# Performance work log

Measured on AMD Instinct MI355X. Metric: run time of the kernel, lower is better.

## Reference

```python
"""Hybrid streaming-encoder trunk: 4 interleaved layers with sandwich RMSNorm.

Even layers use a short gated convolution mixer (LFM2 style). Odd layers use a chunked
gMLP spatial-gating mixer. Every layer also has a 4-head cross-attention into 256 memory
tokens. Each layer's single combined input projection is partitioned into
[mixer paths | memory-attention queries | SiLU gate]. The mixer output and the memory
read are concatenated, multiplied by SiLU(gate), passed through one output projection,
post-normed, and added to the residual.

Inputs:  x (BATCH, SEQ, D_MODEL), mem (BATCH, 256, D_MODEL), plus the parameters.
Output:  (BATCH, SEQ, D_MODEL)
"""
import jax, jax.numpy as jnp
from jax import lax

D_MODEL = 4096
BATCH = 1
SEQ = 16384
DEPTH = 4

N_MIXERS = 2
N_MEM = 256
MIX_WIDTH = D_MODEL
MEM_HEADS = 4
MEM_WIDTH = MIX_WIDTH // 4
MEM_HEAD_DIM = MEM_WIDTH // MEM_HEADS
BRANCH_WIDTH = MIX_WIDTH - MEM_WIDTH
CONV_WIDTH = 3
GMLP_BLOCK = 128
GMLP_GROUPS = 8
GMLP_GROUP_DIM = BRANCH_WIDTH // GMLP_GROUPS
CONV_IN_WIDTH = 3 * BRANCH_WIDTH + MEM_WIDTH + MIX_WIDTH
GMLP_IN_WIDTH = 2 * BRANCH_WIDTH + MEM_WIDTH + MIX_WIDTH
N_CONV_LAYERS = (DEPTH + 1) // 2
N_GMLP_LAYERS = DEPTH // 2
RMS_EPS = 1e-6
LN_EPS = 1e-5


def rms_norm(x, g):
    xf = x.astype(jnp.float32)
    y = xf * lax.rsqrt(jnp.mean(xf * xf, axis=-1, keepdims=True) + RMS_EPS)
    return (y * g.astype(jnp.float32)).astype(x.dtype)


def layer_norm(x, g, b):
    xf = x.astype(jnp.float32)
    mu = jnp.mean(xf, axis=-1, keepdims=True)
    xc = xf - mu
    y = xc * lax.rsqrt(jnp.mean(xc * xc, axis=-1, keepdims=True) + LN_EPS)
    return (y * g.astype(jnp.float32) + b.astype(jnp.float32)).astype(x.dtype)


def memory_attention(q, mem, mem_g, w_kv):
    b, s, _ = q.shape
    m = mem.shape[1]
    kv = rms_norm(mem, mem_g) @ w_kv
    k, v = jnp.split(kv, 2, axis=-1)
    q = q.reshape(b, s, MEM_HEADS, MEM_HEAD_DIM)
    k = k.reshape(b, m, MEM_HEADS, MEM_HEAD_DIM)
    v = v.reshape(b, m, MEM_HEADS, MEM_HEAD_DIM)
    scores = jnp.einsum('bshd,bmhd->bhsm', q, k).astype(jnp.float32) * (MEM_HEAD_DIM ** -0.5)
    p = jax.nn.softmax(scores, axis=-1).astype(v.dtype)
    o = jnp.einsum('bhsm,bmhd->bshd', p, v)
    return o.reshape(b, s, MEM_WIDTH)


def causal_short_conv(h, w):
    s = h.shape[1]
    hp = jnp.pad(h, ((0, 0), (CONV_WIDTH - 1, 0), (0, 0)))
    out = hp[:, 0:s] * w[0]
    for k in range(1, CONV_WIDTH):
        out = out + hp[:, k:k + s] * w[k]
    return out


def conv_branch(paths, w_conv):
    b_gate, c_gate, h = jnp.split(paths, 3, axis=-1)
    return b_gate * causal_short_conv(c_gate * h, w_conv)


def gmlp_branch(paths, ln_g, ln_b, w_s, b_s):
    z = jax.nn.gelu(paths)
    u, v = jnp.split(z, 2, axis=-1)
    v = layer_norm(v, ln_g, ln_b)
    b, s, _ = v.shape
    n_blocks = s // GMLP_BLOCK
    v = v.reshape(b, n_blocks, GMLP_BLOCK, GMLP_GROUPS, GMLP_GROUP_DIM)
    mask = jnp.tril(jnp.ones((GMLP_BLOCK, GMLP_BLOCK), dtype=bool))
    w = jnp.where(mask[None], w_s, jnp.zeros_like(w_s))
    f = jnp.einsum('gts,bnsgd->bntgd', w, v) + jnp.transpose(b_s)[None, None, :, :, None]
    return u * f.reshape(b, s, BRANCH_WIDTH)


def setup_inputs(seed: int = 0) -> dict:
    key = jax.random.key(seed)
    ks = jax.random.split(key, 16)
    f32 = jnp.float32
    x = jax.random.normal(ks[0], (BATCH, SEQ, D_MODEL), f32)
    mem = jax.random.normal(ks[1], (BATCH, N_MEM, D_MODEL), f32)
    pre_norm_g = 1.0 + 0.1 * jax.random.normal(ks[2], (DEPTH, D_MODEL), f32)
    post_norm_g = 1.0 + 0.1 * jax.random.normal(ks[3], (DEPTH, D_MODEL), f32)
    mem_norm_g = 1.0 + 0.1 * jax.random.normal(ks[4], (DEPTH, D_MODEL), f32)
    w_mem_kv = jax.random.normal(ks[5], (DEPTH, D_MODEL, 2 * MEM_WIDTH), f32) * D_MODEL ** -0.5
    w_out = jax.random.normal(ks[6], (DEPTH, MIX_WIDTH, D_MODEL), f32) * MIX_WIDTH ** -0.5
    conv_w_in = jax.random.normal(ks[7], (N_CONV_LAYERS, D_MODEL, CONV_IN_WIDTH), f32) * D_MODEL ** -0.5
    conv_w = jax.random.normal(ks[8], (N_CONV_LAYERS, CONV_WIDTH, BRANCH_WIDTH), f32) * CONV_WIDTH ** -0.5
    gmlp_w_in = jax.random.normal(ks[9], (N_GMLP_LAYERS, D_MODEL, GMLP_IN_WIDTH), f32) * D_MODEL ** -0.5
    gmlp_ln_g = 1.0 + 0.1 * jax.random.normal(ks[10], (N_GMLP_LAYERS, BRANCH_WIDTH), f32)
    gmlp_ln_b = 0.02 * jax.random.normal(ks[11], (N_GMLP_LAYERS, BRANCH_WIDTH), f32)
    gmlp_w_s = jax.random.normal(ks[12], (N_GMLP_LAYERS, GMLP_GROUPS, GMLP_BLOCK, GMLP_BLOCK), f32) * GMLP_BLOCK ** -0.5
    gmlp_b_s = 1.0 + 0.1 * jax.random.normal(ks[13], (N_GMLP_LAYERS, GMLP_GROUPS, GMLP_BLOCK), f32)
    return {"x": x, "mem": mem, "pre_norm_g": pre_norm_g, "post_norm_g": post_norm_g,
            "mem_norm_g": mem_norm_g, "w_mem_kv": w_mem_kv, "w_out": w_out,
            "conv_w_in": conv_w_in, "conv_w": conv_w, "gmlp_w_in": gmlp_w_in,
            "gmlp_ln_g": gmlp_ln_g, "gmlp_ln_b": gmlp_ln_b, "gmlp_w_s": gmlp_w_s,
            "gmlp_b_s": gmlp_b_s}


def reference(x, mem, pre_norm_g, post_norm_g, mem_norm_g, w_mem_kv, w_out,
              conv_w_in, conv_w, gmlp_w_in, gmlp_ln_g, gmlp_ln_b, gmlp_w_s, gmlp_b_s):
    for i in range(DEPTH):
        h = rms_norm(x, pre_norm_g[i])
        j = i // N_MIXERS
        if i % N_MIXERS == 0:
            proj = h @ conv_w_in[j]
            paths, q, z = jnp.split(proj, [3 * BRANCH_WIDTH, 3 * BRANCH_WIDTH + MEM_WIDTH], axis=-1)
            branch = conv_branch(paths, conv_w[j])
        else:
            proj = h @ gmlp_w_in[j]
            paths, q, z = jnp.split(proj, [2 * BRANCH_WIDTH, 2 * BRANCH_WIDTH + MEM_WIDTH], axis=-1)
            branch = gmlp_branch(paths, gmlp_ln_g[j], gmlp_ln_b[j], gmlp_w_s[j], gmlp_b_s[j])
        mem_out = memory_attention(q, mem, mem_norm_g[i], w_mem_kv[i])
        y = jnp.concatenate([branch, mem_out], axis=-1) * jax.nn.silu(z)
        y = y @ w_out[i]
        x = x + rms_norm(y, post_norm_g[i])
    return x
```

## Files before the change

### kernel.hip

```cpp
#include <hip/hip_runtime.h>
#include <cstdio>
#include <cstdint>
namespace pg8 {
#define PG8_LAS __attribute__((address_space(3)))
typedef unsigned short bf16_t;
typedef short bf16x8 __attribute__((ext_vector_type(8)));
typedef float f32x4 __attribute__((ext_vector_type(4)));
typedef unsigned u32x4 __attribute__((ext_vector_type(4)));
constexpr int BM = 256, BK = 64, HALF = 128, HTB = HALF * BK * 2  , STAGE_BYTES = 8 * HTB, NXCD = 8, WGM = 8;

__host__ __device__ __forceinline__ int lds_byte(int r, int c) { const int st = (r >> 4) * 2 + (c >> 5), rr = r & 15, cc = c & 31, ob = rr * 64 + cc * 2; return st * 1024 + (ob ^ (((ob >> 9) & 1) << 5)); }
__host__ __device__ __forceinline__ void stage_rc(int b, int& R, int& C) { const int st = b / 1024, sb = b % 1024, swz = sb ^ (((sb >> 9) & 1) << 5); R = (st >> 1) * 16 + swz / 64; C = (st & 1) * 32 + (swz % 64) / 2; }
__host__ __device__ __forceinline__ int perm32(int rho) { const int n = rho >> 4, i = rho & 15; return 8 * (i >> 2) + 4 * n + (i & 3); }

struct Unit { int pm, pn; };
struct Gemm { const bf16_t* A; const bf16_t* Bt; int M, N, K; };

struct StaticOrder {
    int nM, nN, nwg, G, c;
    __host__ __device__ void init(int M, int N, int G_, int c_) { nM = M / BM; nN = N / BM; nwg = nM * nN; G = G_; c = c_; }
    __host__ __device__ bool next(int i, Unit& u) const {
        const long L = (long)i * G + c; if (L >= nwg) return false;
        int wgid = (int)L; { const int q = nwg / NXCD, r = nwg % NXCD, xcd = wgid % NXCD, off = wgid / NXCD; wgid = (xcd < r ? xcd * (q + 1) : r * (q + 1) + (xcd - r) * q) + off; }
        const int nig = WGM * nN, gid = wgid / nig, fm = gid * WGM, gsz = (nM - fm) < WGM ? (nM - fm) : WGM;
        u.pm = fm + ((wgid % nig) % gsz); u.pn = (wgid % nig) / gsz; return true;
    }
    __device__ __forceinline__ void a_ready(const Unit&) const {}
    __device__ __forceinline__ void done(const Unit&) const {}
};


__device__ __forceinline__ unsigned cvt_pk_bf16(float lo, float hi) { unsigned r; asm("v_cvt_pk_bf16_f32 %0, %1, %2" : "=v"(r) : "v"(lo), "v"(hi)); return r; }
__device__ __forceinline__ float silu_f(float z) { return z * __builtin_amdgcn_rcpf(1.0f + __builtin_amdgcn_exp2f(-1.44269504f * z)); }
__device__ __forceinline__ float gelu_f(float x) { const float u = x * (0.7978845608f + 0.0356774081f * x * x); return x * __builtin_amdgcn_rcpf(1.0f + __builtin_amdgcn_exp2f(-2.88539008f * u)); }
__device__ __forceinline__ unsigned short f2bf1(float f) { unsigned u = __builtin_bit_cast(unsigned, f); return (unsigned short)((u + 0x7fffu + ((u >> 16) & 1u)) >> 16); }

struct EpiProj {
    static constexpr bool PERM = false, AFTER_DRAIN = false;
    bf16_t* base; const float* rstd; float* vst; int gm;
    static constexpr size_t OFF_A2 = (size_t)48 << 20, OFF_Q = (size_t)96 << 20, OFF_SZ = (size_t)112 << 20;
    __device__ __forceinline__ void operator()(const f32x4 (&acc)[2][2][4][2], const Unit& u, int wr, int wc, int fr, int fq) const {
        asm volatile("" : "+v"(fr), "+v"(fq));
        const int pn = u.pn; int kind, p;
        if (gm == 0) { if (pn < 24) { kind = 0; p = pn; } else if (pn < 48) { kind = 1; p = pn - 24; } else if (pn < 52) { kind = 3; p = pn - 48; } else { kind = 4; p = pn - 52; } }
        else         { if (pn < 24) { kind = 2; p = pn; } else if (pn < 36) { kind = 5; p = pn - 24; } else if (pn < 40) { kind = 3; p = pn - 36; } else { kind = 4; p = pn - 40; } }
        const int row0 = u.pm * BM + wr * 64 + fr;
        if (kind <= 2) {
            bf16_t* O = base + ((kind == 1) ? OFF_A2 : (size_t)0); const int col0 = 128 * p + 32 * wc + 8 * fq;
#pragma unroll
            for (int ai = 0; ai < 2; ++ai)
#pragma unroll
                for (int m = 0; m < 4; ++m) { const int r = row0 + ai * HALF + m * 16; const float rs = rstd[r];
                    f32x4 o[2];
#pragma unroll
                    for (int n = 0; n < 2; ++n) { const f32x4 a = acc[ai][0][m][n] * rs, b = acc[ai][1][m][n] * rs;
#pragma unroll
                        for (int j = 0; j < 4; ++j) o[n][j] = (kind == 0) ? a[j] * silu_f(b[j]) : (kind == 1) ? a[j] * b[j] : gelu_f(a[j]) * silu_f(b[j]); }
                    u32x4 w; w.x = cvt_pk_bf16(o[0][0], o[0][1]); w.y = cvt_pk_bf16(o[0][2], o[0][3]); w.z = cvt_pk_bf16(o[1][0], o[1][1]); w.w = cvt_pk_bf16(o[1][2], o[1][3]);
                    *(u32x4*)(O + (size_t)r * 3072 + col0) = w; }
        } else {
            bf16_t* O = base + ((kind == 3) ? OFF_Q : (kind == 4) ? OFF_SZ : OFF_A2); const int ldo = (kind == 5) ? 3072 : 1024; const int col0 = 256 * p + 32 * wc + 8 * fq;
#pragma unroll
            for (int ai = 0; ai < 2; ++ai)
#pragma unroll
                for (int m = 0; m < 4; ++m) { const int r = row0 + ai * HALF + m * 16; const float rs = rstd[r]; float s1 = 0.f, s2 = 0.f;
#pragma unroll
                    for (int bj = 0; bj < 2; ++bj) { f32x4 o[2];
#pragma unroll
                        for (int n = 0; n < 2; ++n) { const f32x4 a = acc[ai][bj][m][n] * rs;
#pragma unroll
                            for (int j = 0; j < 4; ++j) { const float v = (kind == 3) ? a[j] * 0.0625f : (kind == 4) ? silu_f(a[j]) : gelu_f(a[j]); o[n][j] = v; s1 += v; s2 += v * v; } }
                        u32x4 w; w.x = cvt_pk_bf16(o[0][0], o[0][1]); w.y = cvt_pk_bf16(o[0][2], o[0][3]); w.z = cvt_pk_bf16(o[1][0], o[1][1]); w.w = cvt_pk_bf16(o[1][2], o[1][3]);
                        *(u32x4*)(O + (size_t)r * ldo + col0 + bj * HALF) = w; }
                    if (kind == 5) { s1 += __shfl_xor(s1, 16); s1 += __shfl_xor(s1, 32); s2 += __shfl_xor(s2, 16); s2 += __shfl_xor(s2, 32);
                        if (fq == 0) { float* q = vst + ((size_t)r * 48 + p * 4 + wc) * 2; q[0] = s1; q[1] = s2; } } }
        }
    }
};
struct EpiOut {
    static constexpr bool PERM = false, AFTER_DRAIN = false;
    bf16_t* YO; float* yss;
    __device__ __forceinline__ void operator()(const f32x4 (&acc)[2][2][4][2], const Unit& u, int wr, int wc, int fr, int fq) const {
        asm volatile("" : "+v"(fr), "+v"(fq));
        const int row0 = u.pm * BM + wr * 64 + fr, col0 = 256 * u.pn + 32 * wc + 8 * fq;
#pragma unroll
        for (int ai = 0; ai < 2; ++ai)
#pragma unroll
            for (int m = 0; m < 4; ++m) { const int r = row0 + ai * HALF + m * 16; float ss = 0.f;
#pragma unroll
                for (int bj = 0; bj < 2; ++bj) { const f32x4 a = acc[ai][bj][m][0], b = acc[ai][bj][m][1];
                    ss += (a[0] * a[0] + a[1] * a[1]) + (a[2] * a[2] + a[3] * a[3]) + (b[0] * b[0] + b[1] * b[1]) + (b[2] * b[2] + b[3] * b[3]);
                    u32x4 w; w.x = cvt_pk_bf16(a[0], a[1]); w.y = cvt_pk_bf16(a[2], a[3]); w.z = cvt_pk_bf16(b[0], b[1]); w.w = cvt_pk_bf16(b[2], b[3]);
                    *(u32x4*)(YO + (size_t)r * 4096 + col0 + bj * HALF) = w; }
                ss += __shfl_xor(ss, 16); ss += __shfl_xor(ss, 32);
                if (fq == 0) yss[(size_t)r * 64 + u.pn * 4 + wc] = ss; }
    }
};
struct EpiKV {
    static constexpr bool PERM = false, AFTER_DRAIN = false;
    bf16_t* KV; const float* rstdm;
    __device__ __forceinline__ void operator()(const f32x4 (&acc)[2][2][4][2], const Unit& u, int wr, int wc, int fr, int fq) const {
        asm volatile("" : "+v"(fr), "+v"(fq));
        const int l = u.pn >> 3, t = u.pn & 7; bf16_t* base = KV + (size_t)l * (2 * 256 * 1024); const int row0 = wr * 64 + fr;
#pragma unroll
        for (int ai = 0; ai < 2; ++ai)
#pragma unroll
            for (int m = 0; m < 4; ++m) { const int r = row0 + ai * HALF + m * 16; const float rs = rstdm[r];
#pragma unroll
                for (int bj = 0; bj < 2; ++bj) { const f32x4 a = acc[ai][bj][m][0] * rs, b = acc[ai][bj][m][1] * rs;
                    if (t < 4) { u32x4 w; w.x = cvt_pk_bf16(a[0], a[1]); w.y = cvt_pk_bf16(a[2], a[3]); w.z = cvt_pk_bf16(b[0], b[1]); w.w = cvt_pk_bf16(b[2], b[3]);
                        *(u32x4*)(base + (size_t)r * 1024 + 256 * t + bj * HALF + 32 * wc + 8 * fq) = w; }
                    else { bf16_t* vt = base + 256 * 1024 + (size_t)(256 * (t - 4) + bj * HALF + 32 * wc + 8 * fq) * 256 + r;
#pragma unroll
                        for (int j = 0; j < 4; ++j) { vt[(size_t)j * 256] = f2bf1(a[j]); vt[(size_t)(4 + j) * 256] = f2bf1(b[j]); } } } }
    }
};
template <class Epi, class Sched, bool ALIGN_EPI = false, bool SP2 = false>
__device__ __forceinline__ void gemm_phase(PG8_LAS unsigned char* lds, const Gemm g, const Sched& S, const Epi& E) {
    int tid_ = threadIdx.x; asm volatile("" : "+v"(tid_));
    const int tid = tid_, wid = __builtin_amdgcn_readfirstlane(tid >> 6), lane = tid & 63, wr = wid >> 2, wc = wid & 3, fr = lane & 15, fq = lane >> 4;
    const int K = g.K, nt = K / BK;
    unsigned voffA[2], voffB[2];
#pragma unroll
    for (int i = 0; i < 2; ++i) { int R, C; stage_rc(tid * 16 + i * 8192, R, C); const int Rb = Epi::PERM ? ((R & ~31) + perm32(R & 31)) : R;
        voffA[i] = (unsigned)(R * K + C) * 2u; voffB[i] = (unsigned)(Rb * K + C) * 2u; }
    const size_t kstep = (size_t)(BK * 2);
    const size_t hstep = (size_t)HALF * K * 2;
    const size_t tstep = 2 * hstep;
    const unsigned ldsw = (unsigned)wid * 1024u;
    const int aoff = lds_byte(wr * 64 + fr, fq * 8), boff = lds_byte(wc * 32 + fr, fq * 8);
#define PG8_SA(b, h) (((b) * 2 + (h)) * HTB)
#define PG8_SB(b, h) ((4 + (b) * 2 + (h)) * HTB)
#define PG8_STAGE(bufoff, gbase, voff) do { _Pragma("unroll") for (int _i = 0; _i < 2; ++_i) \
        __builtin_amdgcn_global_load_lds((const unsigned*)((const char*)(gbase) + (voff)[_i]), (PG8_LAS unsigned*)(lds + (bufoff) + ldsw + _i * 8192), 16, 0, 0); } while (0)
#define PG8_LDA(dst, b, h) do { _Pragma("unroll") for (int m = 0; m < 4; ++m) _Pragma("unroll") for (int k = 0; k < 2; ++k) dst[m][k] = *(const PG8_LAS bf16x8*)(lds + PG8_SA(b, h) + aoff + m * 2048 + k * 1024); } while (0)
#define PG8_LDB(dst, b, h) do { _Pragma("unroll") for (int n = 0; n < 2; ++n) _Pragma("unroll") for (int k = 0; k < 2; ++k) dst[n][k] = *(const PG8_LAS bf16x8*)(lds + PG8_SB(b, h) + boff + n * 2048 + k * 1024); } while (0)
#define PG8_MMA(ai, bj, At, Bt) do { __builtin_amdgcn_s_setprio(1); _Pragma("unroll") for (int m = 0; m < 4; ++m) _Pragma("unroll") for (int n = 0; n < 2; ++n) _Pragma("unroll") for (int k = 0; k < 2; ++k) \
        acc[ai][bj][m][n] = __builtin_amdgcn_mfma_f32_16x16x32_bf16(Bt[n][k], At[m][k], acc[ai][bj][m][n], 0, 0, 0); __builtin_amdgcn_s_setprio(0); } while (0)
#define PG8_WAIT_V(n) asm volatile("s_waitcnt vmcnt(" #n ")" ::: "memory")
#define PG8_WAIT_L(n) asm volatile("s_waitcnt lgkmcnt(" #n ")" ::: "memory")
#define PG8_BAR __builtin_amdgcn_s_barrier()
#define PG8_SCHED __builtin_amdgcn_sched_barrier(0)
    Unit cur, nxt; int ui = 0;
    if (!S.next(0, cur)) return;
    f32x4 acc[2][2][4][2];
#pragma unroll
    for (int a = 0; a < 2; ++a)
#pragma unroll
        for (int b = 0; b < 2; ++b)
#pragma unroll
            for (int m = 0; m < 4; ++m)
#pragma unroll
                for (int n = 0; n < 2; ++n) acc[a][b][m][n] = (f32x4){0.f, 0.f, 0.f, 0.f};
    bf16x8 At[4][2], B0[2][2], B1[2][2];
    const char* cA = (const char*)g.A + (size_t)cur.pm * tstep; const char* cB = (const char*)g.Bt + (size_t)cur.pn * tstep;
    S.a_ready(cur);
    if constexpr (SP2) {
        PG8_STAGE(PG8_SB(0, 0), cB, voffB); PG8_STAGE(PG8_SB(0, 1), cB + hstep, voffB); PG8_STAGE(PG8_SA(0, 0), cA, voffA); PG8_STAGE(PG8_SA(0, 1), cA + hstep, voffA);
        if (wr == 1) PG8_BAR;
        PG8_WAIT_V(2); PG8_BAR;
        PG8_STAGE(PG8_SB(1, 0), cB + kstep, voffB); PG8_STAGE(PG8_SA(1, 0), cA + kstep, voffA); PG8_STAGE(PG8_SB(1, 1), cB + hstep + kstep, voffB);
        PG8_WAIT_V(6); PG8_BAR;
    } else {
        PG8_STAGE(PG8_SB(0, 0), cB, voffB); PG8_STAGE(PG8_SA(0, 0), cA, voffA); PG8_STAGE(PG8_SB(0, 1), cB + hstep, voffB); PG8_STAGE(PG8_SA(0, 1), cA + hstep, voffA);
        if (wr == 1) PG8_BAR;
        PG8_WAIT_V(4); PG8_BAR;
        PG8_STAGE(PG8_SB(1, 0), cB + kstep, voffB); PG8_STAGE(PG8_SA(1, 0), cA + kstep, voffA); PG8_STAGE(PG8_SB(1, 1), cB + hstep + kstep, voffB);
        PG8_WAIT_V(6); PG8_BAR;
    }
    for (;;) {
        const bool has_next = S.next(ui + 1, nxt);
        const char* nA = has_next ? (const char*)g.A + (size_t)nxt.pm * tstep : cA; const char* nB = has_next ? (const char*)g.Bt + (size_t)nxt.pn * tstep : cB;
        for (int t = 0; t < nt; t += 2) {
            const bool last = (t == nt - 2);
            const char* a1 = cA + (size_t)(t + 1) * kstep;
            const char* a2 = last ? nA : cA + (size_t)(t + 2) * kstep; const char* b2 = last ? nB : cB + (size_t)(t + 2) * kstep;
            const char* a3 = a2 + kstep; const char* b3 = b2 + kstep;
            if (last && has_next) S.a_ready(nxt);
            if constexpr (SP2) {
            PG8_LDB(B0, 0, 0); PG8_LDB(B1, 0, 1); PG8_SCHED; PG8_LDA(At, 0, 0); PG8_STAGE(PG8_SA(1, 1), a1 + hstep, voffA);
            PG8_WAIT_V(8); PG8_WAIT_L(0); PG8_BAR; PG8_MMA(0, 0, At, B0); PG8_MMA(0, 1, At, B1); PG8_BAR; PG8_SCHED;
            PG8_LDA(At, 0, 1); PG8_STAGE(PG8_SB(0, 0), b2, voffB); PG8_STAGE(PG8_SB(0, 1), b2 + hstep, voffB); PG8_STAGE(PG8_SA(0, 0), a2, voffA);
            PG8_WAIT_V(8); PG8_WAIT_L(0); PG8_BAR; PG8_MMA(1, 0, At, B0); PG8_MMA(1, 1, At, B1); PG8_BAR; PG8_SCHED;
            PG8_LDB(B0, 1, 0); PG8_LDB(B1, 1, 1); PG8_SCHED; PG8_LDA(At, 1, 0); PG8_STAGE(PG8_SA(0, 1), a2 + hstep, voffA);
            PG8_WAIT_V(8); PG8_WAIT_L(0); PG8_BAR; PG8_MMA(0, 0, At, B0); PG8_MMA(0, 1, At, B1); PG8_BAR; PG8_SCHED;
            PG8_LDA(At, 1, 1); PG8_STAGE(PG8_SB(1, 0), b3, voffB); PG8_STAGE(PG8_SB(1, 1), b3 + hstep, voffB); PG8_STAGE(PG8_SA(1, 0), a3, voffA);
            PG8_WAIT_V(8); PG8_WAIT_L(0); PG8_BAR; PG8_MMA(1, 0, At, B0); PG8_MMA(1, 1, At, B1); PG8_BAR; PG8_SCHED;
            } else {
            PG8_LDB(B0, 0, 0); PG8_SCHED; PG8_LDA(At, 0, 0); PG8_STAGE(PG8_SA(1, 1), a1 + hstep, voffA);
            PG8_WAIT_L(8); PG8_BAR; PG8_WAIT_L(0); PG8_MMA(0, 0, At, B0); PG8_BAR; PG8_SCHED;
            PG8_LDB(B1, 0, 1); PG8_STAGE(PG8_SB(0, 0), b2, voffB);
            PG8_BAR; PG8_WAIT_L(0); PG8_MMA(0, 1, At, B1); PG8_BAR;
            PG8_LDA(At, 0, 1); PG8_STAGE(PG8_SA(0, 0), a2, voffA);
            PG8_BAR; PG8_WAIT_L(0); PG8_MMA(1, 0, At, B0); PG8_BAR; PG8_SCHED;
            PG8_STAGE(PG8_SB(0, 1), b2 + hstep, voffB);
            PG8_WAIT_V(6); PG8_BAR; PG8_MMA(1, 1, At, B1); PG8_BAR;
            PG8_LDB(B0, 1, 0); PG8_SCHED; PG8_LDA(At, 1, 0); PG8_STAGE(PG8_SA(0, 1), a2 + hstep, voffA);
            PG8_WAIT_L(8); PG8_BAR; PG8_WAIT_L(0); PG8_MMA(0, 0, At, B0); PG8_BAR; PG8_SCHED;
            PG8_LDB(B1, 1, 1); PG8_STAGE(PG8_SB(1, 0), b3, voffB);
            PG8_BAR; PG8_WAIT_L(0); PG8_MMA(0, 1, At, B1); PG8_BAR;
            PG8_LDA(At, 1, 1); PG8_STAGE(PG8_SA(1, 0), a3, voffA);
            PG8_BAR; PG8_WAIT_L(0); PG8_MMA(1, 0, At, B0); PG8_BAR; PG8_SCHED;
            PG8_STAGE(PG8_SB(1, 1), b3 + hstep, voffB);
            PG8_WAIT_V(6); PG8_BAR; PG8_MMA(1, 1, At, B1); PG8_BAR;
            }
        }
        if constexpr (ALIGN_EPI) { if (wr == 0) PG8_BAR; }
        if constexpr (!Epi::AFTER_DRAIN) { E(acc, cur, wr, wc, fr, fq); S.done(cur); }
        if (!has_next) break;
#pragma unroll
        for (int a = 0; a < 2; ++a)
#pragma unroll
            for (int b = 0; b < 2; ++b)
#pragma unroll
                for (int m = 0; m < 4; ++m)
#pragma unroll
                    for (int n = 0; n < 2; ++n) acc[a][b][m][n] = (f32x4){0.f, 0.f, 0.f, 0.f};
        cur = nxt; cA = nA; cB = nB; ++ui;
        if constexpr (ALIGN_EPI) { if (wr == 1) PG8_BAR; }
    }
    PG8_WAIT_V(0);
    if constexpr (!ALIGN_EPI) { if (wr == 0) PG8_BAR; }
    PG8_BAR;
    if constexpr (Epi::AFTER_DRAIN) { E.fused(acc, cur, wr, wc, fr, fq, lds, wid, lane); S.done(cur); }
#undef PG8_SA
#undef PG8_SB
#undef PG8_STAGE
#undef PG8_LDA
#undef PG8_LDB
#undef PG8_MMA
#undef PG8_WAIT_V
#undef PG8_WAIT_L
#undef PG8_BAR
#undef PG8_SCHED
}
}

constexpr int SEQ = 16384, DM = 4096, DEPTH = 4, NMEM = 256, BRW = 3072, MEMW = 1024, NHEAD = 4, HDIM = 256;
constexpr int NIN_CONV = 14336, NIN_GMLP = 11264, NKV = 2048;
constexpr float RMS_EPS = 1e-6f, LNORM_EPS = 1e-5f;
constexpr int NWAVES = 8;
#ifndef MK_ONE_LAUNCH
#define MK_ONE_LAUNCH 1
#endif
constexpr int NPHASE = 2 + 4 * DEPTH;

constexpr size_t MiB = 1u << 20;
constexpr size_t WS_CTL = 0, CTL_ZERO_BYTES = 1 * MiB;
constexpr size_t WS_WIN = 2 * MiB;
constexpr size_t WIN_OFF0 = 0, WIN_OFF1 = 112 * MiB, WIN_OFF2 = 200 * MiB, WIN_OFF3 = 312 * MiB;
constexpr size_t WS_WOUT = WS_WIN + 400 * MiB;
constexpr size_t WS_WKV = WS_WOUT + 128 * MiB;
constexpr size_t WS_MEMB = WS_WKV + 64 * MiB;
constexpr size_t WS_KV = WS_MEMB + 2 * MiB;
constexpr size_t WS_XB = WS_KV + 4 * MiB;
constexpr size_t WS_A1 = WS_XB + 128 * MiB;
constexpr size_t WS_A2 = WS_A1 + 96 * MiB;
constexpr size_t WS_Q = WS_A2 + 96 * MiB;
constexpr size_t WS_SZ = WS_Q + 32 * MiB;
constexpr size_t WS_Y = WS_SZ + 32 * MiB;
constexpr size_t WS_YO = WS_Y + 128 * MiB;
constexpr size_t WS_RSTD = WS_YO + 128 * MiB;
constexpr size_t WS_RSTDM = WS_RSTD + 1 * MiB;
constexpr size_t WS_VST = WS_RSTDM + 1 * MiB;
constexpr size_t WS_YSS = WS_VST + 6 * MiB;
constexpr size_t WS_END = WS_YSS + 4 * MiB;
static_assert(WS_A2 - WS_A1 == 2 * pg8::EpiProj::OFF_A2 && WS_Q - WS_A1 == 2 * pg8::EpiProj::OFF_Q && WS_SZ - WS_A1 == 2 * pg8::EpiProj::OFF_SZ, "EpiProj output offsets");
constexpr int CW_BAR = 4096;

constexpr int RING_BYTES = 131072;
constexpr int LDS_BYTES = 147456;
constexpr int MISC_OFF = LDS_BYTES - 128;

#define GAS __attribute__((address_space(1)))
#define LAS __attribute__((address_space(3)))
typedef unsigned short bf16;
typedef unsigned v4u __attribute__((ext_vector_type(4)));
typedef unsigned v2u __attribute__((ext_vector_type(2)));
typedef float f32x4 __attribute__((ext_vector_type(4)));
typedef short bf16x8 __attribute__((ext_vector_type(8)));
#define LDS_WAIT() asm volatile("s_waitcnt lgkmcnt(0)" ::: "memory")
__device__ __forceinline__ unsigned f2bf(float f) { unsigned u = __builtin_bit_cast(unsigned, f); return (u + 0x7fffu + ((u >> 16) & 1u)) >> 16; }
__device__ __forceinline__ unsigned pk2(float lo, float hi) { return pg8::cvt_pk_bf16(lo, hi); }
__device__ __forceinline__ float bflo(unsigned w) { return __builtin_bit_cast(float, w << 16); }
__device__ __forceinline__ float bfhi(unsigned w) { return __builtin_bit_cast(float, w & 0xffff0000u); }
__device__ __forceinline__ float wave_sum(float v) {
#pragma unroll
    for (int o = 1; o < 64; o <<= 1) v += __shfl_xor(v, o);
    return v;
}

#define XB_TMO      128
#define XB_XCNT(j)  (256  + 64 * (j))
#define XB_XSUB(j)  (1280 + 64 * (j))
#define XB_XGEN(j)  (2304 + 64 * (j))
#define XB_TOP      3328
#define XB_TOPGEN   3392
#define XCD_BAR_WORDS 3456
#define XB_SPIN_CAP (1u << 18)

__device__ __forceinline__ unsigned xb_ld(unsigned* p)              { return __hip_atomic_load(p, __ATOMIC_RELAXED, __HIP_MEMORY_SCOPE_AGENT); }
__device__ __forceinline__ unsigned xb_add(unsigned* p, unsigned v) { return __hip_atomic_fetch_add(p, v, __ATOMIC_RELAXED, __HIP_MEMORY_SCOPE_AGENT); }
__device__ __forceinline__ unsigned xb_xcc_id() { return (unsigned)__builtin_amdgcn_s_getreg((3 << 11) | 20) & 0xFu; }
#define XB_SPIN(cond, bar) do { unsigned _sp = 0; while (cond) { __builtin_amdgcn_s_sleep(1); \
    if ((++_sp & 255u) == 0u) { if (xb_ld(&(bar)[XB_TMO])) break; if (_sp > XB_SPIN_CAP) { atomicAdd(&(bar)[XB_TMO], 1u); break; } } } } while (0)

struct XcdBarrier {
    unsigned* bar; unsigned x;
    volatile LAS unsigned* st;
};
__device__ __forceinline__ XcdBarrier xcd_barrier_post(unsigned* bar, volatile LAS unsigned* st) {
    XcdBarrier b; b.bar = bar; b.x = xb_xcc_id(); b.st = st;
    if (threadIdx.x == 0) (void)xb_add(&bar[XB_XCNT(b.x)], 1u);
    return b;
}
__device__ __forceinline__ void xcd_barrier_complete(unsigned* bar, unsigned x, unsigned& nloc, unsigned& nx) {
    const unsigned G = gridDim.x * gridDim.y * gridDim.z;
    unsigned sum, cnt, mine, sp = 0u;
    for (;;) {
        sum = 0u; cnt = 0u; mine = 0u;
#pragma unroll
        for (unsigned j = 0; j < 16; ++j) { const unsigned c = xb_ld(&bar[XB_XCNT(j)]); sum += c; cnt += (c > 0u) ? 1u : 0u; mine = (j == x) ? c : mine; }
        if (sum == G) break;
        __builtin_amdgcn_s_sleep(1);
        if ((++sp & 255u) == 0u) { if (xb_ld(&bar[XB_TMO])) break; if (sp > XB_SPIN_CAP) { atomicAdd(&bar[XB_TMO], 1u); break; } }
    }
    nloc = mine > 0u ? mine : 1u; nx = cnt > 0u ? cnt : 1u;
}
__device__ __forceinline__ void xcd_barrier(const XcdBarrier& b) {
    asm volatile("s_waitcnt vmcnt(0)" ::: "memory");
    __syncthreads();
    if (threadIdx.x == 0) {
        unsigned* bar = b.bar;
        __builtin_amdgcn_s_waitcnt(0);
        unsigned nloc = b.st[0], nx = b.st[1];
        if (nloc == 0u) { xcd_barrier_complete(bar, b.x, nloc, nx); b.st[0] = nloc; b.st[1] = nx; }
        const unsigned old = xb_add(&bar[XB_XSUB(b.x)], 1u);
        const unsigned gen = old / nloc;
        if (old + 1u == (gen + 1u) * nloc) {
            __builtin_amdgcn_fence(__ATOMIC_RELEASE, "agent");
            asm volatile("s_waitcnt vmcnt(0)" ::: "memory");
            const unsigned og = xb_add(&bar[XB_TOP], 1u);
            const unsigned tg = og / nx;
            if (og + 1u == (tg + 1u) * nx) xb_add(&bar[XB_TOPGEN], 1u);
            else XB_SPIN(xb_ld(&bar[XB_TOPGEN]) == tg, bar);
            __builtin_amdgcn_fence(__ATOMIC_ACQUIRE, "agent");
            xb_add(&bar[XB_XGEN(b.x)], 1u);
            asm volatile("s_waitcnt vmcnt(0)" ::: "memory");
        } else {
            XB_SPIN(xb_ld(&bar[XB_XGEN(b.x)]) == gen, bar);
            __builtin_amdgcn_fence(__ATOMIC_ACQUIRE, "agent");
            asm volatile("s_waitcnt vmcnt(0)" ::: "memory");
        }
    }
    __syncthreads();
}

__device__ __forceinline__ int src32_conv(int gi) { const int pn = gi >> 3, bj = (gi >> 2) & 1, wc = gi & 3;
    if (pn < 24) return (bj ? 10240 : 0) + 128 * pn + 32 * wc;
    if (pn < 48) return (bj ? 6144 : 3072) + 128 * (pn - 24) + 32 * wc;
    if (pn < 52) return 9216 + 256 * (pn - 48) + 128 * bj + 32 * wc;
    return 13312 + 256 * (pn - 52) + 128 * bj + 32 * wc; }
__device__ __forceinline__ int src32_gmlp(int gi) { const int pn = gi >> 3, bj = (gi >> 2) & 1, wc = gi & 3;
    if (pn < 24) return (bj ? 7168 : 0) + 128 * pn + 32 * wc;
    if (pn < 36) return 3072 + 256 * (pn - 24) + 128 * bj + 32 * wc;
    if (pn < 40) return 6144 + 256 * (pn - 36) + 128 * bj + 32 * wc;
    return 10240 + 256 * (pn - 40) + 128 * bj + 32 * wc; }
__device__ __forceinline__ void cvt_item(const float* W, int N, int src32, const float* gk, bf16* WT, int slot0, int k0, LAS float* scr, int lane) {
#pragma unroll 8
    for (int i = 0; i < 32; ++i) { const int kk = 2 * i + (lane >> 5); scr[kk * 33 + (lane & 31)] = W[(size_t)(k0 + kk) * N + src32 + (lane & 31)]; }
    const int c = lane & 7;
    f32x4 g0 = (f32x4){1.f, 1.f, 1.f, 1.f}, g1 = g0;
    if (gk) { g0 = *(const f32x4*)(gk + k0 + 8 * c); g1 = *(const f32x4*)(gk + k0 + 8 * c + 4); }
    LDS_WAIT(); asm volatile("" ::: "memory");
#pragma unroll
    for (int j = 0; j < 4; ++j) { const int n = (lane >> 3) + 8 * j; const LAS float* s = scr + (8 * c) * 33 + pg8::perm32(n);
        v4u o; o.x = pk2(s[0 * 33] * g0[0], s[1 * 33] * g0[1]); o.y = pk2(s[2 * 33] * g0[2], s[3 * 33] * g0[3]); o.z = pk2(s[4 * 33] * g1[0], s[5 * 33] * g1[1]); o.w = pk2(s[6 * 33] * g1[2], s[7 * 33] * g1[3]);
        *(v4u*)(WT + (size_t)(slot0 + n) * DM + k0 + 8 * c) = o; }
    LDS_WAIT(); asm volatile("" ::: "memory");
}
__device__ __forceinline__ void row_to_bf16(const float* xr, bf16* orow, float* rstd_out, int lane) {
    float ss = 0.f;
#pragma unroll
    for (int i = 0; i < 8; ++i) { const int col = 512 * i + 8 * lane; const f32x4 a = *(const f32x4*)(xr + col), b = *(const f32x4*)(xr + col + 4);
        ss += (a[0] * a[0] + a[1] * a[1]) + (a[2] * a[2] + a[3] * a[3]) + (b[0] * b[0] + b[1] * b[1]) + (b[2] * b[2] + b[3] * b[3]);
        v4u o; o.x = pk2(a[0], a[1]); o.y = pk2(a[2], a[3]); o.z = pk2(b[0], b[1]); o.w = pk2(b[2], b[3]); *(v4u*)(orow + col) = o; }
    ss = wave_sum(ss);
    if (lane == 0) *rstd_out = 1.0f / sqrtf(ss * (1.0f / DM) + RMS_EPS);
}

struct Args { const float* in[14]; float* out; unsigned char* ws; int ph_lo, ph_hi; };

__device__ __forceinline__ void p0_convert(const Args& a, unsigned char* ws, LAS unsigned char* lds, int gw, int NGW, int wave, int lane) {
    LAS float* scr = (LAS float*)(lds + wave * 16384);
    const float* x = a.in[0]; const float* mem = a.in[1]; const float* pre_g = a.in[2]; const float* mem_g = a.in[4];
    const float* w_kv = a.in[5]; const float* w_out = a.in[6]; const float* conv_w_in = a.in[7]; const float* gmlp_w_in = a.in[9];
    constexpr int I_KV = 64 * (NKV / 32), I_OUT = 64 * (DM / 32), I_CONV = 64 * (NIN_CONV / 32), I_GMLP = 64 * (NIN_GMLP / 32);
    constexpr int NITEMS = 4 * I_KV + 4 * I_OUT + 2 * I_CONV + 2 * I_GMLP;
    for (int it = gw; it < NITEMS; it += NGW) {
        int r = it; const float* W; const float* gk; bf16* WT; int N, ng, type;
        if (r < 4 * I_KV) { const int l = r / I_KV; r -= l * I_KV; W = w_kv + (size_t)l * DM * NKV; N = NKV; ng = NKV / 32; type = 2; gk = mem_g + l * DM; WT = (bf16*)(ws + WS_WKV) + (size_t)l * NKV * DM; }
        else { r -= 4 * I_KV;
            if (r < 4 * I_OUT) { const int l = r / I_OUT; r -= l * I_OUT; W = w_out + (size_t)l * DM * DM; N = DM; ng = DM / 32; type = 2; gk = nullptr; WT = (bf16*)(ws + WS_WOUT) + (size_t)l * DM * DM; }
            else { r -= 4 * I_OUT;
                if (r < 2 * I_CONV) { const int j = r / I_CONV; r -= j * I_CONV; W = conv_w_in + (size_t)j * DM * NIN_CONV; N = NIN_CONV; ng = NIN_CONV / 32; type = 0; gk = pre_g + (2 * j) * DM; WT = (bf16*)(ws + WS_WIN + (j ? WIN_OFF2 : WIN_OFF0)); }
                else { r -= 2 * I_CONV; const int j = r / I_GMLP; r -= j * I_GMLP; W = gmlp_w_in + (size_t)j * DM * NIN_GMLP; N = NIN_GMLP; ng = NIN_GMLP / 32; type = 1; gk = pre_g + (2 * j + 1) * DM; WT = (bf16*)(ws + WS_WIN + (j ? WIN_OFF3 : WIN_OFF1)); } } }
        const int kb = r / ng, gi = r - kb * ng;
        const int s32 = (type == 0) ? src32_conv(gi) : (type == 1) ? src32_gmlp(gi) : 32 * gi;
        cvt_item(W, N, s32, gk, WT, 32 * gi, 64 * kb, scr, lane);
    }
    for (int m = gw; m < SEQ; m += NGW) row_to_bf16(x + (size_t)m * DM, (bf16*)(ws + WS_XB) + (size_t)m * DM, (float*)(ws + WS_RSTD) + m, lane);
    for (int m = gw; m < NMEM; m += NGW) row_to_bf16(mem + (size_t)m * DM, (bf16*)(ws + WS_MEMB) + (size_t)m * DM, (float*)(ws + WS_RSTDM) + m, lane);
}

__device__ __forceinline__ void attn_task(const bf16* Q, const bf16* SZ, const bf16* Kl, const bf16* VTl, bf16* Y, int t0, int h, int lane) {
    const int fr = lane & 15, fq = lane >> 4;
    bf16x8 qf[8];
    const bf16* qp = Q + (size_t)(t0 + fr) * MEMW + HDIM * h + 8 * fq;
#pragma unroll
    for (int ks = 0; ks < 8; ++ks) qf[ks] = *(const bf16x8*)(qp + 32 * ks);
    f32x4 s[16];
    const bf16* kp = Kl + (size_t)fr * MEMW + HDIM * h + 8 * fq;
#pragma unroll
    for (int mb = 0; mb < 16; ++mb) { f32x4 acc = (f32x4){0.f, 0.f, 0.f, 0.f};
#pragma unroll
        for (int ks = 0; ks < 8; ++ks) { const bf16x8 kf = *(const bf16x8*)(kp + (size_t)mb * 16 * MEMW + 32 * ks); acc = __builtin_amdgcn_mfma_f32_16x16x32_bf16(kf, qf[ks], acc, 0, 0, 0); }
        s[mb] = acc; }
    float mx = s[0][0];
#pragma unroll
    for (int mb = 0; mb < 16; ++mb)
#pragma unroll
        for (int j = 0; j < 4; ++j) mx = fmaxf(mx, s[mb][j]);
    mx = fmaxf(mx, __shfl_xor(mx, 16)); mx = fmaxf(mx, __shfl_xor(mx, 32));
    float sum = 0.f; const float mxl = mx * 1.44269504f;
#pragma unroll
    for (int mb = 0; mb < 16; ++mb)
#pragma unroll
        for (int j = 0; j < 4; ++j) { const float p = __builtin_amdgcn_exp2f(s[mb][j] * 1.44269504f - mxl); s[mb][j] = p; sum += p; }
    sum += __shfl_xor(sum, 16); sum += __shfl_xor(sum, 32);
    const float inv = 1.0f / sum;
    bf16x8 pf[8];
#pragma unroll
    for (int ks2 = 0; ks2 < 8; ++ks2) { v4u w; w.x = pk2(s[2 * ks2][0], s[2 * ks2][1]); w.y = pk2(s[2 * ks2][2], s[2 * ks2][3]); w.z = pk2(s[2 * ks2 + 1][0], s[2 * ks2 + 1][1]); w.w = pk2(s[2 * ks2 + 1][2], s[2 * ks2 + 1][3]);
        pf[ks2] = __builtin_bit_cast(bf16x8, w); }
    const bf16* vp = VTl + (size_t)(HDIM * h + 8 * (fr >> 2) + (fr & 3)) * NMEM + 4 * fq;
    const bf16* szp = SZ + (size_t)(t0 + fr) * MEMW + HDIM * h + 8 * fq;
    bf16* yp = Y + (size_t)(t0 + fr) * DM + BRW + HDIM * h + 8 * fq;
#pragma unroll
    for (int db2 = 0; db2 < 8; ++db2) { f32x4 o0 = (f32x4){0.f, 0.f, 0.f, 0.f}, o1 = o0;
#pragma unroll
        for (int ks2 = 0; ks2 < 8; ++ks2) { const bf16* v0 = vp + (size_t)(32 * db2) * NMEM + 32 * ks2; const bf16* v1 = v0 + 4 * NMEM;
            v4u a0, a1; const v2u x0 = *(const v2u*)v0, x1 = *(const v2u*)(v0 + 16), y0 = *(const v2u*)v1, y1 = *(const v2u*)(v1 + 16);
            a0.x = x0.x; a0.y = x0.y; a0.z = x1.x; a0.w = x1.y; a1.x = y0.x; a1.y = y0.y; a1.z = y1.x; a1.w = y1.y;
            o0 = __builtin_amdgcn_mfma_f32_16x16x32_bf16(__builtin_bit_cast(bf16x8, a0), pf[ks2], o0, 0, 0, 0);
            o1 = __builtin_amdgcn_mfma_f32_16x16x32_bf16(__builtin_bit_cast(bf16x8, a1), pf[ks2], o1, 0, 0, 0); }
        const v4u z = *(const v4u*)(szp + 32 * db2);
        v4u w; w.x = pk2(o0[0] * inv * bflo(z.x), o0[1] * inv * bfhi(z.x)); w.y = pk2(o0[2] * inv * bflo(z.y), o0[3] * inv * bfhi(z.y));
        w.z = pk2(o1[0] * inv * bflo(z.z), o1[1] * inv * bfhi(z.z)); w.w = pk2(o1[2] * inv * bflo(z.w), o1[3] * inv * bfhi(z.w));
        *(v4u*)(yp + 32 * db2) = w; }
}

__device__ __forceinline__ void conv_task(const bf16* GZ, const bf16* CH, const float* cw  , bf16* Y, int task, int lane) {
    const int rsx = task / 6, cs = task - rsx * 6; const int t0 = 32 * rsx, c = 512 * cs + 8 * lane;
    float w0[8], w1[8], w2[8], p2[8], p1[8];
    { const f32x4 a = *(const f32x4*)(cw + c), b = *(const f32x4*)(cw + c + 4), d = *(const f32x4*)(cw + BRW + c), e = *(const f32x4*)(cw + BRW + c + 4), f = *(const f32x4*)(cw + 2 * BRW + c), g = *(const f32x4*)(cw + 2 * BRW + c + 4);
#pragma unroll
      for (int i = 0; i < 4; ++i) { w0[i] = a[i]; w0[4 + i] = b[i]; w1[i] = d[i]; w1[4 + i] = e[i]; w2[i] = f[i]; w2[4 + i] = g[i]; } }
    if (t0 >= 2) { const v4u u2 = *(const v4u*)(CH + (size_t)(t0 - 2) * BRW + c), u1 = *(const v4u*)(CH + (size_t)(t0 - 1) * BRW + c);
        p2[0] = bflo(u2.x); p2[1] = bfhi(u2.x); p2[2] = bflo(u2.y); p2[3] = bfhi(u2.y); p2[4] = bflo(u2.z); p2[5] = bfhi(u2.z); p2[6] = bflo(u2.w); p2[7] = bfhi(u2.w);
        p1[0] = bflo(u1.x); p1[1] = bfhi(u1.x); p1[2] = bflo(u1.y); p1[3] = bfhi(u1.y); p1[4] = bflo(u1.z); p1[5] = bfhi(u1.z); p1[6] = bflo(u1.w); p1[7] = bfhi(u1.w); }
    else {
#pragma unroll
        for (int i = 0; i < 8; ++i) { p2[i] = 0.f; p1[i] = 0.f; } }
#pragma unroll 4
    for (int t = t0; t < t0 + 32; ++t) {
        const v4u uc = *(const v4u*)(CH + (size_t)t * BRW + c), ug = *(const v4u*)(GZ + (size_t)t * BRW + c);
        float cu[8], gz[8], o[8];
        cu[0] = bflo(uc.x); cu[1] = bfhi(uc.x); cu[2] = bflo(uc.y); cu[3] = bfhi(uc.y); cu[4] = bflo(uc.z); cu[5] = bfhi(uc.z); cu[6] = bflo(uc.w); cu[7] = bfhi(uc.w);
        gz[0] = bflo(ug.x); gz[1] = bfhi(ug.x); gz[2] = bflo(ug.y); gz[3] = bfhi(ug.y); gz[4] = bflo(ug.z); gz[5] = bfhi(ug.z); gz[6] = bflo(ug.w); gz[7] = bfhi(ug.w);
#pragma unroll
        for (int i = 0; i < 8; ++i) { o[i] = gz[i] * (w0[i] * p2[i] + w1[i] * p1[i] + w2[i] * cu[i]); p2[i] = p1[i]; p1[i] = cu[i]; }
        v4u w; w.x = pk2(o[0], o[1]); w.y = pk2(o[2], o[3]); w.z = pk2(o[4], o[5]); w.w = pk2(o[6], o[7]);
        *(v4u*)(Y + (size_t)t * DM + c) = w; }
}

constexpr int SP_LD = 136;
constexpr int SP_WL = 0, SP_VTL = 128 * SP_LD * 2, SP_MU = SP_VTL + 384 * SP_LD * 2, SP_RS = SP_MU + 512, SP_END = SP_RS + 512;
static_assert(SP_END <= MISC_OFF, "spatial LDS map");
__device__ __forceinline__ void spatial_unit(const bf16* VG, const bf16* UZ, const float* vst, const float* Wg, const float* bsg, const float* lng, const float* lnb, bf16* Y, int nb, int g, LAS unsigned char* lds, int tid) {
    LAS bf16* WL = (LAS bf16*)(lds + SP_WL); LAS bf16* VTL = (LAS bf16*)(lds + SP_VTL); LAS float* MU = (LAS float*)(lds + SP_MU); LAS float* RS = (LAS float*)(lds + SP_RS);
    const int lane = tid & 63, wave = __builtin_amdgcn_readfirstlane(tid >> 6), fr = lane & 15, fq = lane >> 4;
    if (tid < 128) { const float* q = vst + (size_t)(128 * nb + tid) * 96; float s1 = 0.f, s2 = 0.f;
#pragma unroll 8
        for (int k = 0; k < 48; ++k) { s1 += q[2 * k]; s2 += q[2 * k + 1]; }
        const float mu = s1 * (1.0f / BRW), var = s2 * (1.0f / BRW) - mu * mu; MU[tid] = mu; RS[tid] = 1.0f / sqrtf(var + LNORM_EPS); }
    { const int t = tid >> 2, s0 = (tid & 3) * 32;
#pragma unroll
        for (int q = 0; q < 4; ++q) { const int sb = s0 + 8 * q; const f32x4 a = *(const f32x4*)(Wg + t * 128 + sb), b = *(const f32x4*)(Wg + t * 128 + sb + 4);
            float v[8] = {a[0], a[1], a[2], a[3], b[0], b[1], b[2], b[3]};
#pragma unroll
            for (int e = 0; e < 8; ++e) v[e] = (sb + e <= t) ? v[e] : 0.f;
            v4u o; o.x = pk2(v[0], v[1]); o.y = pk2(v[2], v[3]); o.z = pk2(v[4], v[5]); o.w = pk2(v[6], v[7]);
            *(LAS v4u*)(WL + t * SP_LD + sb) = o; } }
    __syncthreads();
    { const int s = (lane & 31) + 32 * (wave & 3); const float mu = MU[s], rs = RS[s];
#pragma unroll 4
        for (int it = 0; it < 12; ++it) { const int c = 8 * ((lane >> 5) + 2 * (wave >> 2) + 4 * it);
            const v4u u = *(const v4u*)(VG + (size_t)(128 * nb + s) * BRW + 384 * g + c);
            const f32x4 g0 = *(const f32x4*)(lng + 384 * g + c), g1 = *(const f32x4*)(lng + 384 * g + c + 4), b0 = *(const f32x4*)(lnb + 384 * g + c), b1 = *(const f32x4*)(lnb + 384 * g + c + 4);
            float v[8] = {bflo(u.x), bfhi(u.x), bflo(u.y), bfhi(u.y), bflo(u.z), bfhi(u.z), bflo(u.w), bfhi(u.w)};
#pragma unroll
            for (int e = 0; e < 8; ++e) { const float gg = e < 4 ? g0[e & 3] : g1[e & 3], bb = e < 4 ? b0[e & 3] : b1[e & 3]; VTL[(c + e) * SP_LD + s] = (bf16)f2bf((v[e] - mu) * rs * gg + bb); } } }
    __syncthreads();
    const int th = wave >> 2, d0w = 96 * (wave & 3);
    f32x4 acc[4][3][2];
#pragma unroll
    for (int i = 0; i < 4; ++i)
#pragma unroll
        for (int dp = 0; dp < 3; ++dp) { acc[i][dp][0] = (f32x4){0.f, 0.f, 0.f, 0.f}; acc[i][dp][1] = (f32x4){0.f, 0.f, 0.f, 0.f}; }
#pragma unroll
    for (int i = 0; i < 4; ++i) { const int tb = th ? ((i == 0) ? 1 : (i == 1) ? 2 : (i == 2) ? 5 : 6) : ((i == 0) ? 0 : (i == 1) ? 3 : (i == 2) ? 4 : 7); const int kmax = tb >> 1;
#pragma unroll
        for (int ks = 0; ks < 4; ++ks) if (ks <= kmax) {
            const bf16x8 bw = *(const LAS bf16x8*)(WL + (16 * tb + fr) * SP_LD + 32 * ks + 8 * fq);
#pragma unroll
            for (int dp = 0; dp < 3; ++dp)
#pragma unroll
                for (int e = 0; e < 2; ++e) { const bf16x8 av = *(const LAS bf16x8*)(VTL + (d0w + 32 * dp + 8 * (fr >> 2) + 4 * e + (fr & 3)) * SP_LD + 32 * ks + 8 * fq);
                    acc[i][dp][e] = __builtin_amdgcn_mfma_f32_16x16x32_bf16(av, bw, acc[i][dp][e], 0, 0, 0); } } }
#pragma unroll
    for (int i = 0; i < 4; ++i) { const int tb = th ? ((i == 0) ? 1 : (i == 1) ? 2 : (i == 2) ? 5 : 6) : ((i == 0) ? 0 : (i == 1) ? 3 : (i == 2) ? 4 : 7);
        const int tl = 16 * tb + fr; const float bs = bsg[tl]; const size_t row = (size_t)(128 * nb + tl);
#pragma unroll
        for (int dp = 0; dp < 3; ++dp) { const int d = 384 * g + d0w + 32 * dp + 8 * fq; const v4u u = *(const v4u*)(UZ + row * BRW + d);
            const f32x4 f0 = acc[i][dp][0] + bs, f1 = acc[i][dp][1] + bs;
            v4u w; w.x = pk2(bflo(u.x) * f0[0], bfhi(u.x) * f0[1]); w.y = pk2(bflo(u.y) * f0[2], bfhi(u.y) * f0[3]); w.z = pk2(bflo(u.z) * f1[0], bfhi(u.z) * f1[1]); w.w = pk2(bflo(u.w) * f1[2], bfhi(u.w) * f1[3]);
            *(v4u*)(Y + row * DM + d) = w; } }
    __syncthreads();
}

__device__ __forceinline__ void p4_rows(const bf16* YO, const float* yss, const float* gpost, bf16* XB, float* rstd, float* out, bool last, int gw, int NGW, int lane) {
    for (int m = gw; m < SEQ; m += NGW) {
        const float tot = wave_sum(yss[(size_t)m * 64 + lane]); const float rsy = 1.0f / sqrtf(tot * (1.0f / DM) + RMS_EPS);
        float ss = 0.f;
#pragma unroll 2
        for (int i = 0; i < 8; ++i) { const int col = 512 * i + 8 * lane;
            const v4u yo = *(const v4u*)(YO + (size_t)m * DM + col), xb = *(const v4u*)(XB + (size_t)m * DM + col); const f32x4 g0 = *(const f32x4*)(gpost + col), g1 = *(const f32x4*)(gpost + col + 4);
            float xn[8];
            xn[0] = bflo(xb.x) + bflo(yo.x) * rsy * g0[0]; xn[1] = bfhi(xb.x) + bfhi(yo.x) * rsy * g0[1]; xn[2] = bflo(xb.y) + bflo(yo.y) * rsy * g0[2]; xn[3] = bfhi(xb.y) + bfhi(yo.y) * rsy * g0[3];
            xn[4] = bflo(xb.z) + bflo(yo.z) * rsy * g1[0]; xn[5] = bfhi(xb.z) + bfhi(yo.z) * rsy * g1[1]; xn[6] = bflo(xb.w) + bflo(yo.w) * rsy * g1[2]; xn[7] = bfhi(xb.w) + bfhi(yo.w) * rsy * g1[3];
#pragma unroll
            for (int e = 0; e < 8; ++e) ss += xn[e] * xn[e];
            if (last) { *(f32x4*)(out + (size_t)m * DM + col) = (f32x4){xn[0], xn[1], xn[2], xn[3]}; *(f32x4*)(out + (size_t)m * DM + col + 4) = (f32x4){xn[4], xn[5], xn[6], xn[7]}; }
            else { v4u w; w.x = pk2(xn[0], xn[1]); w.y = pk2(xn[2], xn[3]); w.z = pk2(xn[4], xn[5]); w.w = pk2(xn[6], xn[7]); *(v4u*)(XB + (size_t)m * DM + col) = w; } }
        if (!last) { ss = wave_sum(ss); if (lane == 0) rstd[m] = 1.0f / sqrtf(ss * (1.0f / DM) + RMS_EPS); }
    }
}

__global__ void __launch_bounds__(NWAVES * 64, 2) mk_fwd(Args args) {
    extern __shared__ __attribute__((aligned(16))) unsigned char lds_raw[];
    LAS unsigned char* lds = (LAS unsigned char*)lds_raw;
    const int G = gridDim.x, NGW = G * NWAVES;
    unsigned char* ws = args.ws;
    const int lo = args.ph_lo, hi = args.ph_hi;
    if (threadIdx.x < 32) ((LAS unsigned*)(lds + MISC_OFF))[threadIdx.x] = 0u;
    __syncthreads();
    XcdBarrier bar; bar.bar = (unsigned*)(ws + WS_CTL) + CW_BAR; bar.x = 0; bar.st = (volatile LAS unsigned*)(lds + MISC_OFF);
    if (hi - lo > 1) bar = xcd_barrier_post((unsigned*)(ws + WS_CTL) + CW_BAR, (volatile LAS unsigned*)(lds + MISC_OFF));
#define IN(k) (lo <= (k) && (k) < hi)
#define OPAQUE_IDS() int tid_ = threadIdx.x; asm volatile("" : "+v"(tid_)); const int tid = tid_, lane = tid & 63, wave = __builtin_amdgcn_readfirstlane(tid >> 6); int bx_ = blockIdx.x; asm volatile("" : "+s"(bx_)); const int gw = bx_ * NWAVES + wave; (void)gw; (void)lane
#define SEAM(k) do { if (IN(k) && IN((k) + 1)) xcd_barrier(bar); } while (0)

    bf16* const XB = (bf16*)(ws + WS_XB); bf16* const A1 = (bf16*)(ws + WS_A1); bf16* const A2 = (bf16*)(ws + WS_A2); bf16* const QB = (bf16*)(ws + WS_Q); bf16* const SZ = (bf16*)(ws + WS_SZ);
    bf16* const YB = (bf16*)(ws + WS_Y); bf16* const YO = (bf16*)(ws + WS_YO); bf16* const KVB = (bf16*)(ws + WS_KV);
    float* const RSTD = (float*)(ws + WS_RSTD); float* const RSTDM = (float*)(ws + WS_RSTDM); float* const VST = (float*)(ws + WS_VST); float* const YSS = (float*)(ws + WS_YSS);

    if (IN(0)) { OPAQUE_IDS(); p0_convert(args, ws, lds, gw, NGW, wave, lane); }
    SEAM(0);
    if (IN(1)) {
        pg8::Gemm g{(const bf16*)(ws + WS_MEMB), (const bf16*)(ws + WS_WKV), NMEM, DEPTH * NKV, DM}; pg8::StaticOrder S; S.init(NMEM, DEPTH * NKV, G, (int)blockIdx.x);
        pg8::EpiKV E{KVB, RSTDM};
        pg8::gemm_phase<pg8::EpiKV, pg8::StaticOrder, true, true>(lds, g, S, E);
    }
    SEAM(1);
    for (int L = 0; L < DEPTH; ++L) {
        const int k0 = 2 + 4 * L, gm = L & 1, jj = L >> 1;
        if (IN(k0)) {
            const size_t woff = (L == 0) ? WIN_OFF0 : (L == 1) ? WIN_OFF1 : (L == 2) ? WIN_OFF2 : WIN_OFF3; const int nin = gm ? NIN_GMLP : NIN_CONV;
            pg8::Gemm g{XB, (const bf16*)(ws + WS_WIN + woff), SEQ, nin, DM}; pg8::StaticOrder S; S.init(SEQ, nin, G, (int)blockIdx.x);
            pg8::EpiProj E{A1, RSTD, VST, gm};
            pg8::gemm_phase<pg8::EpiProj, pg8::StaticOrder, true, true>(lds, g, S, E);
        }
        SEAM(k0);
        if (IN(k0 + 1)) { OPAQUE_IDS();
            const bf16* Kl = KVB + (size_t)L * (2 * 256 * 1024); const bf16* VTl = Kl + 256 * 1024;
            if (gm) {
                const float* ws_w = args.in[12] + (size_t)jj * 8 * 128 * 128; const float* bs = args.in[13] + (size_t)jj * 8 * 128; const float* lng = args.in[10] + (size_t)jj * BRW; const float* lnb = args.in[11] + (size_t)jj * BRW;
                for (int un = bx_; un < 1024; un += G) { const int nb = un >> 3, gg = un & 7;
                    spatial_unit(A2, A1, VST, ws_w + (size_t)gg * 128 * 128, bs + gg * 128, lng, lnb, YB, nb, gg, lds, tid); }
            } else {
                const float* cw = args.in[8] + (size_t)jj * 3 * BRW;
                for (int task = gw; task < 512 * 6; task += NGW) conv_task(A1, A2, cw, YB, task, lane);
            }
            for (int task = gw; task < (SEQ / 16) * NHEAD; task += NGW) attn_task(QB, SZ, Kl, VTl, YB, 16 * (task >> 2), task & 3, lane);
        }
        SEAM(k0 + 1);
        if (IN(k0 + 2)) {
            pg8::Gemm g{YB, (const bf16*)(ws + WS_WOUT) + (size_t)L * DM * DM, SEQ, DM, DM}; pg8::StaticOrder S; S.init(SEQ, DM, G, (int)blockIdx.x);
            pg8::EpiOut E{YO, YSS};
            pg8::gemm_phase<pg8::EpiOut, pg8::StaticOrder, true, true>(lds, g, S, E);
        }
        SEAM(k0 + 2);
        if (IN(k0 + 3)) { OPAQUE_IDS(); p4_rows(YO, YSS, args.in[3] + (size_t)L * DM, XB, RSTD, args.out, L == DEPTH - 1, gw, NGW, lane); }
        if (L < DEPTH - 1) SEAM(k0 + 3);
    }
#undef IN
#undef SEAM
}

extern "C" void kernel_launch(void* const* d_in, const int* in_sizes, int n_in, void* d_out, int out_size, void* d_ws, size_t ws_size, hipStream_t stream) {
    static int grid = 0;
    if (grid == 0) {
        if (n_in != 14 || in_sizes[0] != SEQ * DM || out_size != SEQ * DM || ws_size < WS_END) { fprintf(stderr, "kernel_launch: unexpected shapes / workspace (n_in %d, in0 %d, out %d, ws %zu, need %zu); nothing launched\n", n_in, n_in > 0 ? in_sizes[0] : -1, out_size, ws_size, (size_t)WS_END); grid = -1; return; }
        int dev = 0, cus = 0, per_cu = 0;
        if (hipGetDevice(&dev) != hipSuccess || hipDeviceGetAttribute(&cus, hipDeviceAttributeMultiprocessorCount, dev) != hipSuccess) { grid = -1; return; }
        if (hipFuncSetAttribute((const void*)mk_fwd, hipFuncAttributeMaxDynamicSharedMemorySize, LDS_BYTES) != hipSuccess) { fprintf(stderr, "kernel_launch: hipFuncSetAttribute failed\n"); grid = -1; return; }
        if (hipOccupancyMaxActiveBlocksPerMultiprocessor(&per_cu, (const void*)mk_fwd, NWAVES * 64, LDS_BYTES) != hipSuccess || per_cu < 1) { fprintf(stderr, "kernel_launch: occupancy query says %d\n", per_cu); }
        (void)hipGetLastError();
        grid = cus;
    }
    if (grid < 0) return;
    if (hipMemsetAsync((char*)d_ws + WS_CTL, 0, CTL_ZERO_BYTES, stream) != hipSuccess) return;
    Args a{};
    for (int i = 0; i < 14; ++i) a.in[i] = (const float*)d_in[i];
    a.out = (float*)d_out; a.ws = (unsigned char*)d_ws;
#if MK_ONE_LAUNCH
    a.ph_lo = 0; a.ph_hi = NPHASE;
    hipLaunchKernelGGL(mk_fwd, dim3(grid), dim3(NWAVES * 64), LDS_BYTES, stream, a);
#else
    for (int k = 0; k < NPHASE; ++k) { a.ph_lo = k; a.ph_hi = k + 1; hipLaunchKernelGGL(mk_fwd, dim3(grid), dim3(NWAVES * 64), LDS_BYTES, stream, a); }
#endif
}
```

Before: 9.053 ms.

## Pre-normalize activations into bf16 buffer and restructure memory attention with LDS-staged K/V

The RMS norm scale is now applied when rows are converted to bf16, written to a new normalized buffer (HN) that the input-projection and KV GEMMs read. This removes the per-row rstd loads and multiplies from the GEMM epilogues, at the cost of an extra 128 MiB of bf16 writes per layer. Memory attention moves from per-wave tasks that read K/V from global memory to workgroup tasks of 256 tokens per head. Each workgroup stages K and then V^T in LDS and reuses them across 8 waves, each handling two 16-token groups. Repeat macros for phase timing are also added, but they default to 1.

Result: faster. 8.632 ms (-4.6%).

```diff
diff --git a/kernel.hip b/kernel.hip
--- a/kernel.hip
+++ b/kernel.hip
@@ -37,7 +37,7 @@
 
 struct EpiProj {
     static constexpr bool PERM = false, AFTER_DRAIN = false;
-    bf16_t* base; const float* rstd; float* vst; int gm;
+    bf16_t* base; float* vst; int gm;
     static constexpr size_t OFF_A2 = (size_t)48 << 20, OFF_Q = (size_t)96 << 20, OFF_SZ = (size_t)112 << 20;
     __device__ __forceinline__ void operator()(const f32x4 (&acc)[2][2][4][2], const Unit& u, int wr, int wc, int fr, int fq) const {
         asm volatile("" : "+v"(fr), "+v"(fq));
@@ -50,10 +50,10 @@
 #pragma unroll
             for (int ai = 0; ai < 2; ++ai)
 #pragma unroll
-                for (int m = 0; m < 4; ++m) { const int r = row0 + ai * HALF + m * 16; const float rs = rstd[r];
+                for (int m = 0; m < 4; ++m) { const int r = row0 + ai * HALF + m * 16;
                     f32x4 o[2];
 #pragma unroll
-                    for (int n = 0; n < 2; ++n) { const f32x4 a = acc[ai][0][m][n] * rs, b = acc[ai][1][m][n] * rs;
+                    for (int n = 0; n < 2; ++n) { const f32x4 a = acc[ai][0][m][n], b = acc[ai][1][m][n];
 #pragma unroll
                         for (int j = 0; j < 4; ++j) o[n][j] = (kind == 0) ? a[j] * silu_f(b[j]) : (kind == 1) ? a[j] * b[j] : gelu_f(a[j]) * silu_f(b[j]); }
                     u32x4 w; w.x = cvt_pk_bf16(o[0][0], o[0][1]); w.y = cvt_pk_bf16(o[0][2], o[0][3]); w.z = cvt_pk_bf16(o[1][0], o[1][1]); w.w = cvt_pk_bf16(o[1][2], o[1][3]);
@@ -63,11 +63,11 @@
 #pragma unroll
             for (int ai = 0; ai < 2; ++ai)
 #pragma unroll
-                for (int m = 0; m < 4; ++m) { const int r = row0 + ai * HALF + m * 16; const float rs = rstd[r]; float s1 = 0.f, s2 = 0.f;
+                for (int m = 0; m < 4; ++m) { const int r = row0 + ai * HALF + m * 16; float s1 = 0.f, s2 = 0.f;
 #pragma unroll
                     for (int bj = 0; bj < 2; ++bj) { f32x4 o[2];
 #pragma unroll
-                        for (int n = 0; n < 2; ++n) { const f32x4 a = acc[ai][bj][m][n] * rs;
+                        for (int n = 0; n < 2; ++n) { const f32x4 a = acc[ai][bj][m][n];
 #pragma unroll
                             for (int j = 0; j < 4; ++j) { const float v = (kind == 3) ? a[j] * 0.0625f : (kind == 4) ? silu_f(a[j]) : gelu_f(a[j]); o[n][j] = v; s1 += v; s2 += v * v; } }
                         u32x4 w; w.x = cvt_pk_bf16(o[0][0], o[0][1]); w.y = cvt_pk_bf16(o[0][2], o[0][3]); w.z = cvt_pk_bf16(o[1][0], o[1][1]); w.w = cvt_pk_bf16(o[1][2], o[1][3]);
@@ -98,16 +98,16 @@
 };
 struct EpiKV {
     static constexpr bool PERM = false, AFTER_DRAIN = false;
-    bf16_t* KV; const float* rstdm;
+    bf16_t* KV;
     __device__ __forceinline__ void operator()(const f32x4 (&acc)[2][2][4][2], const Unit& u, int wr, int wc, int fr, int fq) const {
         asm volatile("" : "+v"(fr), "+v"(fq));
         const int l = u.pn >> 3, t = u.pn & 7; bf16_t* base = KV + (size_t)l * (2 * 256 * 1024); const int row0 = wr * 64 + fr;
 #pragma unroll
         for (int ai = 0; ai < 2; ++ai)
 #pragma unroll
-            for (int m = 0; m < 4; ++m) { const int r = row0 + ai * HALF + m * 16; const float rs = rstdm[r];
-#pragma unroll
-                for (int bj = 0; bj < 2; ++bj) { const f32x4 a = acc[ai][bj][m][0] * rs, b = acc[ai][bj][m][1] * rs;
+            for (int m = 0; m < 4; ++m) { const int r = row0 + ai * HALF + m * 16;
+#pragma unroll
+                for (int bj = 0; bj < 2; ++bj) { const f32x4 a = acc[ai][bj][m][0], b = acc[ai][bj][m][1];
                     if (t < 4) { u32x4 w; w.x = cvt_pk_bf16(a[0], a[1]); w.y = cvt_pk_bf16(a[2], a[3]); w.z = cvt_pk_bf16(b[0], b[1]); w.w = cvt_pk_bf16(b[2], b[3]);
                         *(u32x4*)(base + (size_t)r * 1024 + 256 * t + bj * HALF + 32 * wc + 8 * fq) = w; }
                     else { bf16_t* vt = base + 256 * 1024 + (size_t)(256 * (t - 4) + bj * HALF + 32 * wc + 8 * fq) * 256 + r;
@@ -244,6 +244,27 @@
 #define MK_ONE_LAUNCH 1
 #endif
 constexpr int NPHASE = 2 + 4 * DEPTH;
+#ifndef REP_P0
+#define REP_P0 1
+#endif
+#ifndef REP_P1
+#define REP_P1 1
+#endif
+#ifndef REP_P2
+#define REP_P2 1
+#endif
+#ifndef REP_P3
+#define REP_P3 1
+#endif
+#ifndef REP_KV
+#define REP_KV 1
+#endif
+#ifndef REP_BAR
+#define REP_BAR 1
+#endif
+#ifndef DRY_P4
+#define DRY_P4 0
+#endif
 
 constexpr size_t MiB = 1u << 20;
 constexpr size_t WS_CTL = 0, CTL_ZERO_BYTES = 1 * MiB;
@@ -264,7 +285,8 @@
 constexpr size_t WS_RSTDM = WS_RSTD + 1 * MiB;
 constexpr size_t WS_VST = WS_RSTDM + 1 * MiB;
 constexpr size_t WS_YSS = WS_VST + 6 * MiB;
-constexpr size_t WS_END = WS_YSS + 4 * MiB;
+constexpr size_t WS_HN = WS_YSS + 4 * MiB;
+constexpr size_t WS_END = WS_HN + 128 * MiB;
 static_assert(WS_A2 - WS_A1 == 2 * pg8::EpiProj::OFF_A2 && WS_Q - WS_A1 == 2 * pg8::EpiProj::OFF_Q && WS_SZ - WS_A1 == 2 * pg8::EpiProj::OFF_SZ, "EpiProj output offsets");
 constexpr int CW_BAR = 4096;
 
@@ -379,14 +401,17 @@
         *(v4u*)(WT + (size_t)(slot0 + n) * DM + k0 + 8 * c) = o; }
     LDS_WAIT(); asm volatile("" ::: "memory");
 }
-__device__ __forceinline__ void row_to_bf16(const float* xr, bf16* orow, float* rstd_out, int lane) {
-    float ss = 0.f;
-#pragma unroll
-    for (int i = 0; i < 8; ++i) { const int col = 512 * i + 8 * lane; const f32x4 a = *(const f32x4*)(xr + col), b = *(const f32x4*)(xr + col + 4);
-        ss += (a[0] * a[0] + a[1] * a[1]) + (a[2] * a[2] + a[3] * a[3]) + (b[0] * b[0] + b[1] * b[1]) + (b[2] * b[2] + b[3] * b[3]);
-        v4u o; o.x = pk2(a[0], a[1]); o.y = pk2(a[2], a[3]); o.z = pk2(b[0], b[1]); o.w = pk2(b[2], b[3]); *(v4u*)(orow + col) = o; }
+__device__ __forceinline__ void row_to_bf16(const float* xr, bf16* orow  , bf16* nrow, int lane) {
+    f32x4 v[16]; float ss = 0.f;
+#pragma unroll
+    for (int i = 0; i < 8; ++i) { const int col = 512 * i + 8 * lane; const f32x4 a = *(const f32x4*)(xr + col), b = *(const f32x4*)(xr + col + 4); v[2 * i] = a; v[2 * i + 1] = b;
+        ss += (a[0] * a[0] + a[1] * a[1]) + (a[2] * a[2] + a[3] * a[3]) + (b[0] * b[0] + b[1] * b[1]) + (b[2] * b[2] + b[3] * b[3]); }
     ss = wave_sum(ss);
-    if (lane == 0) *rstd_out = 1.0f / sqrtf(ss * (1.0f / DM) + RMS_EPS);
+    const float rs = 1.0f / sqrtf(ss * (1.0f / DM) + RMS_EPS);
+#pragma unroll
+    for (int i = 0; i < 8; ++i) { const int col = 512 * i + 8 * lane; const f32x4 a = v[2 * i], b = v[2 * i + 1];
+        if (orow) { v4u o; o.x = pk2(a[0], a[1]); o.y = pk2(a[2], a[3]); o.z = pk2(b[0], b[1]); o.w = pk2(b[2], b[3]); *(v4u*)(orow + col) = o; }
+        v4u n; n.x = pk2(a[0] * rs, a[1] * rs); n.y = pk2(a[2] * rs, a[3] * rs); n.z = pk2(b[0] * rs, b[1] * rs); n.w = pk2(b[2] * rs, b[3] * rs); *(v4u*)(nrow + col) = n; }
 }
 
 struct Args { const float* in[14]; float* out; unsigned char* ws; int ph_lo, ph_hi; };
@@ -409,55 +434,75 @@
         const int s32 = (type == 0) ? src32_conv(gi) : (type == 1) ? src32_gmlp(gi) : 32 * gi;
         cvt_item(W, N, s32, gk, WT, 32 * gi, 64 * kb, scr, lane);
     }
-    for (int m = gw; m < SEQ; m += NGW) row_to_bf16(x + (size_t)m * DM, (bf16*)(ws + WS_XB) + (size_t)m * DM, (float*)(ws + WS_RSTD) + m, lane);
-    for (int m = gw; m < NMEM; m += NGW) row_to_bf16(mem + (size_t)m * DM, (bf16*)(ws + WS_MEMB) + (size_t)m * DM, (float*)(ws + WS_RSTDM) + m, lane);
-}
-
-__device__ __forceinline__ void attn_task(const bf16* Q, const bf16* SZ, const bf16* Kl, const bf16* VTl, bf16* Y, int t0, int h, int lane) {
-    const int fr = lane & 15, fq = lane >> 4;
-    bf16x8 qf[8];
-    const bf16* qp = Q + (size_t)(t0 + fr) * MEMW + HDIM * h + 8 * fq;
-#pragma unroll
-    for (int ks = 0; ks < 8; ++ks) qf[ks] = *(const bf16x8*)(qp + 32 * ks);
-    f32x4 s[16];
-    const bf16* kp = Kl + (size_t)fr * MEMW + HDIM * h + 8 * fq;
-#pragma unroll
-    for (int mb = 0; mb < 16; ++mb) { f32x4 acc = (f32x4){0.f, 0.f, 0.f, 0.f};
-#pragma unroll
-        for (int ks = 0; ks < 8; ++ks) { const bf16x8 kf = *(const bf16x8*)(kp + (size_t)mb * 16 * MEMW + 32 * ks); acc = __builtin_amdgcn_mfma_f32_16x16x32_bf16(kf, qf[ks], acc, 0, 0, 0); }
-        s[mb] = acc; }
-    float mx = s[0][0];
-#pragma unroll
-    for (int mb = 0; mb < 16; ++mb)
-#pragma unroll
-        for (int j = 0; j < 4; ++j) mx = fmaxf(mx, s[mb][j]);
-    mx = fmaxf(mx, __shfl_xor(mx, 16)); mx = fmaxf(mx, __shfl_xor(mx, 32));
-    float sum = 0.f; const float mxl = mx * 1.44269504f;
-#pragma unroll
-    for (int mb = 0; mb < 16; ++mb)
-#pragma unroll
-        for (int j = 0; j < 4; ++j) { const float p = __builtin_amdgcn_exp2f(s[mb][j] * 1.44269504f - mxl); s[mb][j] = p; sum += p; }
-    sum += __shfl_xor(sum, 16); sum += __shfl_xor(sum, 32);
-    const float inv = 1.0f / sum;
-    bf16x8 pf[8];
-#pragma unroll
-    for (int ks2 = 0; ks2 < 8; ++ks2) { v4u w; w.x = pk2(s[2 * ks2][0], s[2 * ks2][1]); w.y = pk2(s[2 * ks2][2], s[2 * ks2][3]); w.z = pk2(s[2 * ks2 + 1][0], s[2 * ks2 + 1][1]); w.w = pk2(s[2 * ks2 + 1][2], s[2 * ks2 + 1][3]);
-        pf[ks2] = __builtin_bit_cast(bf16x8, w); }
-    const bf16* vp = VTl + (size_t)(HDIM * h + 8 * (fr >> 2) + (fr & 3)) * NMEM + 4 * fq;
-    const bf16* szp = SZ + (size_t)(t0 + fr) * MEMW + HDIM * h + 8 * fq;
-    bf16* yp = Y + (size_t)(t0 + fr) * DM + BRW + HDIM * h + 8 * fq;
-#pragma unroll
-    for (int db2 = 0; db2 < 8; ++db2) { f32x4 o0 = (f32x4){0.f, 0.f, 0.f, 0.f}, o1 = o0;
-#pragma unroll
-        for (int ks2 = 0; ks2 < 8; ++ks2) { const bf16* v0 = vp + (size_t)(32 * db2) * NMEM + 32 * ks2; const bf16* v1 = v0 + 4 * NMEM;
-            v4u a0, a1; const v2u x0 = *(const v2u*)v0, x1 = *(const v2u*)(v0 + 16), y0 = *(const v2u*)v1, y1 = *(const v2u*)(v1 + 16);
-            a0.x = x0.x; a0.y = x0.y; a0.z = x1.x; a0.w = x1.y; a1.x = y0.x; a1.y = y0.y; a1.z = y1.x; a1.w = y1.y;
-            o0 = __builtin_amdgcn_mfma_f32_16x16x32_bf16(__builtin_bit_cast(bf16x8, a0), pf[ks2], o0, 0, 0, 0);
-            o1 = __builtin_amdgcn_mfma_f32_16x16x32_bf16(__builtin_bit_cast(bf16x8, a1), pf[ks2], o1, 0, 0, 0); }
-        const v4u z = *(const v4u*)(szp + 32 * db2);
-        v4u w; w.x = pk2(o0[0] * inv * bflo(z.x), o0[1] * inv * bfhi(z.x)); w.y = pk2(o0[2] * inv * bflo(z.y), o0[3] * inv * bfhi(z.y));
-        w.z = pk2(o1[0] * inv * bflo(z.z), o1[1] * inv * bfhi(z.z)); w.w = pk2(o1[2] * inv * bflo(z.w), o1[3] * inv * bfhi(z.w));
-        *(v4u*)(yp + 32 * db2) = w; }
+    for (int m = gw; m < SEQ; m += NGW) row_to_bf16(x + (size_t)m * DM, (bf16*)(ws + WS_XB) + (size_t)m * DM, (bf16*)(ws + WS_HN) + (size_t)m * DM, lane);
+    for (int m = gw; m < NMEM; m += NGW) row_to_bf16(mem + (size_t)m * DM, nullptr, (bf16*)(ws + WS_MEMB) + (size_t)m * DM, lane);
+}
+
+constexpr int AT_LD = 264;
+static_assert(256 * AT_LD * 2 <= MISC_OFF, "attention LDS map");
+__device__ __forceinline__ void attn_stage(const bf16* src, size_t row_pitch, LAS unsigned char* lds, int tid) {
+    v4u r[16];
+#pragma unroll
+    for (int it = 0; it < 16; ++it) { const int idx = it * 512 + tid; r[it] = *(const v4u*)(src + (size_t)(idx >> 5) * row_pitch + 8 * (idx & 31)); }
+#pragma unroll
+    for (int it = 0; it < 16; ++it) { const int idx = it * 512 + tid; *(LAS v4u*)(lds + (idx >> 5) * (AT_LD * 2) + 16 * (idx & 31)) = r[it]; }
+}
+__device__ __forceinline__ void attn_wg(const bf16* Q, const bf16* SZ, const bf16* Kl, const bf16* VTl, bf16* Y, int pb, int h, LAS unsigned char* lds, int tid) {
+    const int lane = tid & 63, wave = __builtin_amdgcn_readfirstlane(tid >> 6), fr = lane & 15, fq = lane >> 4;
+    const int t0 = 256 * pb + 32 * wave;
+    attn_stage(Kl + HDIM * h, MEMW, lds, tid);
+    const bf16* qp0 = Q + (size_t)(t0 + fr) * MEMW + HDIM * h + 8 * fq; const bf16* qp1 = qp0 + (size_t)16 * MEMW;
+    bf16x8 qa = *(const bf16x8*)qp0, qb = *(const bf16x8*)qp1;
+    __syncthreads();
+    const LAS bf16* lrow = (const LAS bf16*)lds + (8 * (fr >> 2) + (fr & 3)) * AT_LD + 8 * fq;
+    f32x4 s[2][16];
+#pragma unroll
+    for (int i = 0; i < 16; ++i) { s[0][i] = (f32x4){0.f, 0.f, 0.f, 0.f}; s[1][i] = s[0][i]; }
+#pragma unroll 1
+    for (int ks = 0; ks < 8; ++ks) {
+        const int kn = (ks < 7) ? ks + 1 : 7; const bf16x8 qan = *(const bf16x8*)(qp0 + 32 * kn), qbn = *(const bf16x8*)(qp1 + 32 * kn);
+#pragma unroll
+        for (int g = 0; g < 8; ++g)
+#pragma unroll
+            for (int e = 0; e < 2; ++e) { const bf16x8 kf = *(const LAS bf16x8*)(lrow + (32 * g + 4 * e) * AT_LD + 32 * ks);
+                s[0][2 * g + e] = __builtin_amdgcn_mfma_f32_16x16x32_bf16(kf, qa, s[0][2 * g + e], 0, 0, 0); s[1][2 * g + e] = __builtin_amdgcn_mfma_f32_16x16x32_bf16(kf, qb, s[1][2 * g + e], 0, 0, 0); }
+        qa = qan; qb = qbn; }
+    float inv[2]; bf16x8 pf[2][8];
+#pragma unroll
+    for (int tg = 0; tg < 2; ++tg) { float mx = s[tg][0][0];
+#pragma unroll
+        for (int i = 0; i < 16; ++i)
+#pragma unroll
+            for (int j = 0; j < 4; ++j) mx = fmaxf(mx, s[tg][i][j]);
+        mx = fmaxf(mx, __shfl_xor(mx, 16)); mx = fmaxf(mx, __shfl_xor(mx, 32));
+        float sum = 0.f; const float mxl = mx * 1.44269504f;
+#pragma unroll
+        for (int i = 0; i < 16; ++i)
+#pragma unroll
+            for (int j = 0; j < 4; ++j) { const float p = __builtin_amdgcn_exp2f(s[tg][i][j] * 1.44269504f - mxl); s[tg][i][j] = p; sum += p; }
+        sum += __shfl_xor(sum, 16); sum += __shfl_xor(sum, 32); inv[tg] = 1.0f / sum;
+#pragma unroll
+        for (int g = 0; g < 8; ++g) { v4u w; w.x = pk2(s[tg][2 * g][0], s[tg][2 * g][1]); w.y = pk2(s[tg][2 * g][2], s[tg][2 * g][3]); w.z = pk2(s[tg][2 * g + 1][0], s[tg][2 * g + 1][1]); w.w = pk2(s[tg][2 * g + 1][2], s[tg][2 * g + 1][3]);
+            pf[tg][g] = __builtin_bit_cast(bf16x8, w); } }
+    __syncthreads();
+    attn_stage(VTl + (size_t)HDIM * h * NMEM, NMEM, lds, tid);
+    __syncthreads();
+#pragma unroll 1
+    for (int db2 = 0; db2 < 8; ++db2) { f32x4 o[2][2];
+#pragma unroll
+        for (int tg = 0; tg < 2; ++tg) { o[tg][0] = (f32x4){0.f, 0.f, 0.f, 0.f}; o[tg][1] = o[tg][0]; }
+#pragma unroll
+        for (int ks2 = 0; ks2 < 8; ++ks2)
+#pragma unroll
+            for (int e = 0; e < 2; ++e) { const bf16x8 vf = *(const LAS bf16x8*)(lrow + (32 * db2 + 4 * e) * AT_LD + 32 * ks2);
+                o[0][e] = __builtin_amdgcn_mfma_f32_16x16x32_bf16(vf, pf[0][ks2], o[0][e], 0, 0, 0); o[1][e] = __builtin_amdgcn_mfma_f32_16x16x32_bf16(vf, pf[1][ks2], o[1][e], 0, 0, 0); }
+#pragma unroll
+        for (int tg = 0; tg < 2; ++tg) { const size_t t = (size_t)(t0 + 16 * tg + fr); const int col = HDIM * h + 32 * db2 + 8 * fq; const float iv = inv[tg];
+            const v4u z = *(const v4u*)(SZ + t * MEMW + col);
+            v4u w; w.x = pk2(o[tg][0][0] * iv * bflo(z.x), o[tg][0][1] * iv * bfhi(z.x)); w.y = pk2(o[tg][0][2] * iv * bflo(z.y), o[tg][0][3] * iv * bfhi(z.y));
+            w.z = pk2(o[tg][1][0] * iv * bflo(z.z), o[tg][1][1] * iv * bfhi(z.z)); w.w = pk2(o[tg][1][2] * iv * bflo(z.w), o[tg][1][3] * iv * bfhi(z.w));
+            *(v4u*)(Y + t * DM + BRW + col) = w; } }
+    __syncthreads();
 }
 
 __device__ __forceinline__ void conv_task(const bf16* GZ, const bf16* CH, const float* cw  , bf16* Y, int task, int lane) {
@@ -539,21 +584,23 @@
     __syncthreads();
 }
 
-__device__ __forceinline__ void p4_rows(const bf16* YO, const float* yss, const float* gpost, bf16* XB, float* rstd, float* out, bool last, int gw, int NGW, int lane) {
+__device__ __forceinline__ void p4_rows(const bf16* YO, const float* yss, const float* gpost, bf16* XB, bf16* HN, float* out, bool last, int gw, int NGW, int lane) {
     for (int m = gw; m < SEQ; m += NGW) {
         const float tot = wave_sum(yss[(size_t)m * 64 + lane]); const float rsy = 1.0f / sqrtf(tot * (1.0f / DM) + RMS_EPS);
-        float ss = 0.f;
-#pragma unroll 2
+        float ss = 0.f; float xn[8][8];
+#pragma unroll
         for (int i = 0; i < 8; ++i) { const int col = 512 * i + 8 * lane;
             const v4u yo = *(const v4u*)(YO + (size_t)m * DM + col), xb = *(const v4u*)(XB + (size_t)m * DM + col); const f32x4 g0 = *(const f32x4*)(gpost + col), g1 = *(const f32x4*)(gpost + col + 4);
-            float xn[8];
-            xn[0] = bflo(xb.x) + bflo(yo.x) * rsy * g0[0]; xn[1] = bfhi(xb.x) + bfhi(yo.x) * rsy * g0[1]; xn[2] = bflo(xb.y) + bflo(yo.y) * rsy * g0[2]; xn[3] = bfhi(xb.y) + bfhi(yo.y) * rsy * g0[3];
-            xn[4] = bflo(xb.z) + bflo(yo.z) * rsy * g1[0]; xn[5] = bfhi(xb.z) + bfhi(yo.z) * rsy * g1[1]; xn[6] = bflo(xb.w) + bflo(yo.w) * rsy * g1[2]; xn[7] = bfhi(xb.w) + bfhi(yo.w) * rsy * g1[3];
-#pragma unroll
-            for (int e = 0; e < 8; ++e) ss += xn[e] * xn[e];
-            if (last) { *(f32x4*)(out + (size_t)m * DM + col) = (f32x4){xn[0], xn[1], xn[2], xn[3]}; *(f32x4*)(out + (size_t)m * DM + col + 4) = (f32x4){xn[4], xn[5], xn[6], xn[7]}; }
-            else { v4u w; w.x = pk2(xn[0], xn[1]); w.y = pk2(xn[2], xn[3]); w.z = pk2(xn[4], xn[5]); w.w = pk2(xn[6], xn[7]); *(v4u*)(XB + (size_t)m * DM + col) = w; } }
-        if (!last) { ss = wave_sum(ss); if (lane == 0) rstd[m] = 1.0f / sqrtf(ss * (1.0f / DM) + RMS_EPS); }
+            xn[i][0] = bflo(xb.x) + bflo(yo.x) * rsy * g0[0]; xn[i][1] = bfhi(xb.x) + bfhi(yo.x) * rsy * g0[1]; xn[i][2] = bflo(xb.y) + bflo(yo.y) * rsy * g0[2]; xn[i][3] = bfhi(xb.y) + bfhi(yo.y) * rsy * g0[3];
+            xn[i][4] = bflo(xb.z) + bflo(yo.z) * rsy * g1[0]; xn[i][5] = bfhi(xb.z) + bfhi(yo.z) * rsy * g1[1]; xn[i][6] = bflo(xb.w) + bflo(yo.w) * rsy * g1[2]; xn[i][7] = bfhi(xb.w) + bfhi(yo.w) * rsy * g1[3];
+#pragma unroll
+            for (int e = 0; e < 8; ++e) ss += xn[i][e] * xn[i][e];
+            if (last) { *(f32x4*)(out + (size_t)m * DM + col) = (f32x4){xn[i][0], xn[i][1], xn[i][2], xn[i][3]}; *(f32x4*)(out + (size_t)m * DM + col + 4) = (f32x4){xn[i][4], xn[i][5], xn[i][6], xn[i][7]}; }
+            else { v4u w; w.x = pk2(xn[i][0], xn[i][1]); w.y = pk2(xn[i][2], xn[i][3]); w.z = pk2(xn[i][4], xn[i][5]); w.w = pk2(xn[i][6], xn[i][7]); *(v4u*)(XB + (size_t)m * DM + col) = w; } }
+        if (!last) { ss = wave_sum(ss); const float rs = 1.0f / sqrtf(ss * (1.0f / DM) + RMS_EPS);
+#pragma unroll
+            for (int i = 0; i < 8; ++i) { const int col = 512 * i + 8 * lane;
+                v4u w; w.x = pk2(xn[i][0] * rs, xn[i][1] * rs); w.y = pk2(xn[i][2] * rs, xn[i][3] * rs); w.z = pk2(xn[i][4] * rs, xn[i][5] * rs); w.w = pk2(xn[i][6] * rs, xn[i][7] * rs); *(v4u*)(HN + (size_t)m * DM + col) = w; } }
     }
 }
 
@@ -569,30 +616,30 @@
     if (hi - lo > 1) bar = xcd_barrier_post((unsigned*)(ws + WS_CTL) + CW_BAR, (volatile LAS unsigned*)(lds + MISC_OFF));
 #define IN(k) (lo <= (k) && (k) < hi)
 #define OPAQUE_IDS() int tid_ = threadIdx.x; asm volatile("" : "+v"(tid_)); const int tid = tid_, lane = tid & 63, wave = __builtin_amdgcn_readfirstlane(tid >> 6); int bx_ = blockIdx.x; asm volatile("" : "+s"(bx_)); const int gw = bx_ * NWAVES + wave; (void)gw; (void)lane
-#define SEAM(k) do { if (IN(k) && IN((k) + 1)) xcd_barrier(bar); } while (0)
+#define SEAM(k) do { if (IN(k) && IN((k) + 1)) for (int rb_ = 0; rb_ < REP_BAR; ++rb_) xcd_barrier(bar); } while (0)
 
     bf16* const XB = (bf16*)(ws + WS_XB); bf16* const A1 = (bf16*)(ws + WS_A1); bf16* const A2 = (bf16*)(ws + WS_A2); bf16* const QB = (bf16*)(ws + WS_Q); bf16* const SZ = (bf16*)(ws + WS_SZ);
     bf16* const YB = (bf16*)(ws + WS_Y); bf16* const YO = (bf16*)(ws + WS_YO); bf16* const KVB = (bf16*)(ws + WS_KV);
-    float* const RSTD = (float*)(ws + WS_RSTD); float* const RSTDM = (float*)(ws + WS_RSTDM); float* const VST = (float*)(ws + WS_VST); float* const YSS = (float*)(ws + WS_YSS);
-
-    if (IN(0)) { OPAQUE_IDS(); p0_convert(args, ws, lds, gw, NGW, wave, lane); }
+    float* const VST = (float*)(ws + WS_VST); float* const YSS = (float*)(ws + WS_YSS); bf16* const HN = (bf16*)(ws + WS_HN);
+
+    if (IN(0)) { for (int rep = 0; rep < REP_P0; ++rep) { OPAQUE_IDS(); p0_convert(args, ws, lds, gw, NGW, wave, lane); } }
     SEAM(0);
-    if (IN(1)) {
+    if (IN(1)) for (int rep = 0; rep < REP_KV; ++rep) {
         pg8::Gemm g{(const bf16*)(ws + WS_MEMB), (const bf16*)(ws + WS_WKV), NMEM, DEPTH * NKV, DM}; pg8::StaticOrder S; S.init(NMEM, DEPTH * NKV, G, (int)blockIdx.x);
-        pg8::EpiKV E{KVB, RSTDM};
+        pg8::EpiKV E{KVB};
         pg8::gemm_phase<pg8::EpiKV, pg8::StaticOrder, true, true>(lds, g, S, E);
     }
     SEAM(1);
     for (int L = 0; L < DEPTH; ++L) {
         const int k0 = 2 + 4 * L, gm = L & 1, jj = L >> 1;
-        if (IN(k0)) {
+        if (IN(k0)) for (int rep = 0; rep < REP_P1; ++rep) {
             const size_t woff = (L == 0) ? WIN_OFF0 : (L == 1) ? WIN_OFF1 : (L == 2) ? WIN_OFF2 : WIN_OFF3; const int nin = gm ? NIN_GMLP : NIN_CONV;
-            pg8::Gemm g{XB, (const bf16*)(ws + WS_WIN + woff), SEQ, nin, DM}; pg8::StaticOrder S; S.init(SEQ, nin, G, (int)blockIdx.x);
-            pg8::EpiProj E{A1, RSTD, VST, gm};
+            pg8::Gemm g{HN, (const bf16*)(ws + WS_WIN + woff), SEQ, nin, DM}; pg8::StaticOrder S; S.init(SEQ, nin, G, (int)blockIdx.x);
+            pg8::EpiProj E{A1, VST, gm};
             pg8::gemm_phase<pg8::EpiProj, pg8::StaticOrder, true, true>(lds, g, S, E);
         }
         SEAM(k0);
-        if (IN(k0 + 1)) { OPAQUE_IDS();
+        if (IN(k0 + 1)) for (int rep = 0; rep < REP_P2; ++rep) { OPAQUE_IDS();
             const bf16* Kl = KVB + (size_t)L * (2 * 256 * 1024); const bf16* VTl = Kl + 256 * 1024;
             if (gm) {
                 const float* ws_w = args.in[12] + (size_t)jj * 8 * 128 * 128; const float* bs = args.in[13] + (size_t)jj * 8 * 128; const float* lng = args.in[10] + (size_t)jj * BRW; const float* lnb = args.in[11] + (size_t)jj * BRW;
@@ -602,16 +649,16 @@
                 const float* cw = args.in[8] + (size_t)jj * 3 * BRW;
                 for (int task = gw; task < 512 * 6; task += NGW) conv_task(A1, A2, cw, YB, task, lane);
             }
-            for (int task = gw; task < (SEQ / 16) * NHEAD; task += NGW) attn_task(QB, SZ, Kl, VTl, YB, 16 * (task >> 2), task & 3, lane);
+            for (int task = bx_; task < (SEQ / 256) * NHEAD; task += G) attn_wg(QB, SZ, Kl, VTl, YB, task >> 2, task & 3, lds, tid);
         }
         SEAM(k0 + 1);
-        if (IN(k0 + 2)) {
+        if (IN(k0 + 2)) for (int rep = 0; rep < REP_P3; ++rep) {
             pg8::Gemm g{YB, (const bf16*)(ws + WS_WOUT) + (size_t)L * DM * DM, SEQ, DM, DM}; pg8::StaticOrder S; S.init(SEQ, DM, G, (int)blockIdx.x);
             pg8::EpiOut E{YO, YSS};
             pg8::gemm_phase<pg8::EpiOut, pg8::StaticOrder, true, true>(lds, g, S, E);
         }
         SEAM(k0 + 2);
-        if (IN(k0 + 3)) { OPAQUE_IDS(); p4_rows(YO, YSS, args.in[3] + (size_t)L * DM, XB, RSTD, args.out, L == DEPTH - 1, gw, NGW, lane); }
+        if (IN(k0 + 3)) { OPAQUE_IDS(); p4_rows(YO, YSS, args.in[3] + (size_t)L * DM, XB, HN, args.out, L == DEPTH - 1, gw, NGW, lane); }
         if (L < DEPTH - 1) SEAM(k0 + 3);
     }
 #undef IN
```
